# Kernel optimization log

Measured on AMD Instinct MI355X. Metric: run time of the kernel, lower is better.

The kernel has to match this reference:

```python
"""One inference step of a hybrid decoder trunk (Hymba-style parallel head groups).

Each layer: h = RMSNorm(x); ONE combined input projection h @ w_in whose columns are
partitioned into
  - RWKV-7 group (6 heads x 64): r, k, v, decay low-rank input, in-context-rate low-rank input
    (token-shifted with a learned per-column lerp to the previous token's projected row),
  - stick-breaking attention group (6 heads x 64): q, k, v (no positional encoding),
  - memory cross-attention group (4 heads x 64): q (keys/values come from RMSNorm(mem)),
  - SiLU gate path of the full mixing width (one gate per branch width).
Branch outputs (each times its SiLU gate) are concatenated -> ONE output projection ->
residual add. After the layer stack: final RMSNorm.

Inputs:
  x_prompt (BATCH, SEQ, D_MODEL), mem_prompt (BATCH, 256, D_MODEL),
  x_sample (DEC_BATCH, DEC_SEQ, D_MODEL),
  cache_sb_k, cache_sb_v (DEPTH, N_POOL, PAGE_SIZE, SB_HEADS, HEAD_DIM)  paged stick-breaking K/V,
  page_table (DEC_BATCH, N_PAGES) int32,
  state_wkv (DEPTH, DEC_BATCH, RWKV_HEADS, HEAD_DIM, HEAD_DIM)  RWKV-7 matrix state [value, key],
  state_shift (DEPTH, DEC_BATCH, RWKV_COLS)  previous token's projected RWKV columns,
  cache_mem_k, cache_mem_v (DEPTH, DEC_BATCH, N_MEM, X_HEADS, HEAD_DIM)  memory K/V,
  then the weights.
Output tuple:
  y_prompt (BATCH, SEQ, D_MODEL), y_sample (DEC_BATCH, DEC_SEQ, D_MODEL),
  new_sb_k_prompt, new_sb_v_prompt (DEPTH, BATCH, SEQ, SB_HEADS, HEAD_DIM),
  new_wkv_prompt (DEPTH, BATCH, RWKV_HEADS, HEAD_DIM, HEAD_DIM),
  new_shift_prompt (DEPTH, BATCH, RWKV_COLS),
  new_mem_k_prompt, new_mem_v_prompt (DEPTH, BATCH, N_MEM, X_HEADS, HEAD_DIM),
  new_sb_k_sample, new_sb_v_sample (DEPTH, DEC_BATCH, DEC_SEQ, SB_HEADS, HEAD_DIM),
  new_wkv_sample (DEPTH, DEC_BATCH, RWKV_HEADS, HEAD_DIM, HEAD_DIM),
  new_shift_sample (DEPTH, DEC_BATCH, RWKV_COLS).
"""
import math, functools
import jax, jax.numpy as jnp
from jax import lax


D_MODEL = 1024
BATCH = 4
SEQ = 4096
DEPTH = 1
DEC_BATCH = 32
DEC_SEQ = 1
PAST_LEN = 16384
PAGE_SIZE = 128

HEAD_DIM = 64
RWKV_HEADS = 6
SB_HEADS = 6
X_HEADS = 4
N_MEM = 256
RWKV_W = RWKV_HEADS * HEAD_DIM
SB_W = SB_HEADS * HEAD_DIM
X_W = X_HEADS * HEAD_DIM
D_MIX = RWKV_W + SB_W + X_W
LORA_W = 64
LORA_A = 64
RWKV_COLS = 3 * RWKV_W + LORA_W + LORA_A
SB_COLS = 3 * SB_W
GATE_COLS = D_MIX
D_IN = RWKV_COLS + SB_COLS + X_W + GATE_COLS
Q_BLOCK = 128
NORM_EPS = 1e-6
GN_EPS = 64e-5
DECAY_SCALE = math.exp(-0.5)
ATTN_SCALE = HEAD_DIM ** -0.5
SB_BIAS_INIT = -8.0


def rmsnorm(x, g):
    xf = x.astype(jnp.float32)
    y = xf * lax.rsqrt(jnp.mean(xf * xf, axis=-1, keepdims=True) + NORM_EPS)
    return (y * g.astype(jnp.float32)).astype(x.dtype)


def split_heads(t, h):
    return t.reshape(t.shape[:-1] + (h, HEAD_DIM))


def rwkv7_branch(p_rw, prev_row, s0, mu_shift, w0, w_lora_b, a0, a_lora_b, k_k, k_a, r_k, lnx_g, lnx_b):
    """RWKV-7 time mixing, per-token recurrence. p_rw (B,T,RWKV_COLS), prev_row (B,RWKV_COLS),
    s0 (B,H,N,N). Returns output (B,T,RWKV_W), final state, last projected row."""
    f32 = jnp.float32
    pf = p_rw.astype(f32)
    prev = jnp.concatenate([prev_row.astype(f32)[:, None, :], pf[:, :-1]], axis=1)
    xs = pf + (prev - pf) * mu_shift.astype(f32)
    r, k, v, xw, xa = jnp.split(xs, [RWKV_W, 2 * RWKV_W, 3 * RWKV_W, 3 * RWKV_W + LORA_W], axis=-1)
    log_w = -DECAY_SCALE * jax.nn.sigmoid(w0.astype(f32) + jnp.tanh(xw) @ w_lora_b.astype(f32))
    a = jax.nn.sigmoid(a0.astype(f32) + xa @ a_lora_b.astype(f32))
    kk = split_heads(k * k_k.astype(f32), RWKV_HEADS)
    kk = kk * lax.rsqrt(jnp.maximum(jnp.sum(kk * kk, axis=-1, keepdims=True), 1e-12))
    k = k * (1.0 + (a - 1.0) * k_a.astype(f32))
    r, k, v, w, a = [split_heads(t, RWKV_HEADS) for t in (r, k, v, jnp.exp(log_w), a)]

    def step(S, inp):
        r_t, w_t, k_t, v_t, kk_t, a_t = inp
        s_kk = jnp.einsum('bhvk,bhk->bhv', S, kk_t)
        S = (S * w_t[:, :, None, :]
             - s_kk[..., None] * (kk_t * a_t)[:, :, None, :]
             + v_t[..., None] * k_t[:, :, None, :])
        return S, jnp.einsum('bhvk,bhk->bhv', S, r_t)

    seq = tuple(jnp.moveaxis(t, 1, 0) for t in (r, w, k, v, kk, a))
    s_fin, o = lax.scan(step, s0.astype(f32), seq)
    o = jnp.moveaxis(o, 0, 1)
    mean = jnp.mean(o, axis=-1, keepdims=True)
    var = jnp.mean(jnp.square(o - mean), axis=-1, keepdims=True)
    o = (o - mean) * lax.rsqrt(var + GN_EPS)
    o = o.reshape(o.shape[:2] + (RWKV_W,)) * lnx_g.astype(f32) + lnx_b.astype(f32)
    bonus = jnp.sum(r * k * r_k.astype(f32), axis=-1, keepdims=True) * v
    o = o + bonus.reshape(o.shape)
    return o.astype(p_rw.dtype), s_fin.astype(s0.dtype), p_rw[:, -1]


def sb_attend(q, k, v, bias, q_pos, k_pos):
    """Stick-breaking attention. q (B,Tq,H,D), k/v (B,Tk,H,D), bias (H,). Strictly causal (s < t).
    z = q.k/sqrt(d) + bias_h; A[t,s] = sigmoid(z_ts) * prod_{s<j<t} (1 - sigmoid(z_tj)), in log space."""
    z = jnp.einsum('bqhd,bkhd->bhqk', q, k, preferred_element_type=jnp.float32) * ATTN_SCALE
    z = z + bias.astype(jnp.float32)[None, :, None, None]
    mask = k_pos[None, :] < q_pos[:, None]
    log_not = jnp.where(mask, jax.nn.log_sigmoid(-z), 0.0)
    after = lax.cumsum(log_not, axis=3, reverse=True) - log_not
    A = jnp.where(mask, jnp.exp(jax.nn.log_sigmoid(z) + after), 0.0)
    o = jnp.einsum('bhqk,bkhd->bqhd', A, v.astype(jnp.float32))
    return o.astype(q.dtype)


def sb_prompt(q, k, v, bias):
    B, T = q.shape[0], q.shape[1]
    nb = T // Q_BLOCK
    qb = jnp.moveaxis(q.reshape(B, nb, Q_BLOCK, SB_HEADS, HEAD_DIM), 1, 0)
    k_pos = jnp.arange(T)

    def blk(args):
        q_i, i = args
        q_pos = i * Q_BLOCK + jnp.arange(Q_BLOCK)
        return sb_attend(q_i, k, v, bias, q_pos, k_pos)

    o = lax.map(blk, (qb, jnp.arange(nb)))
    return jnp.moveaxis(o, 0, 1).reshape(B, T, SB_W)


def sb_sample(q, k, v, bias, past_k, past_v):
    B, T = q.shape[0], q.shape[1]
    P = past_k.shape[1]
    k_all = jnp.concatenate([past_k.astype(k.dtype), k], axis=1)
    v_all = jnp.concatenate([past_v.astype(v.dtype), v], axis=1)
    q_pos = P + jnp.arange(T)
    k_pos = jnp.arange(P + T)
    return sb_attend(q, k_all, v_all, bias, q_pos, k_pos).reshape(B, T, SB_W)


def memory_kv(mem, g, wk, wv):
    h = rmsnorm(mem, g)
    return split_heads(h @ wk, X_HEADS), split_heads(h @ wv, X_HEADS)


def cross_attend(q, mk, mv):
    s = jnp.einsum('bqhd,bmhd->bhqm', q, mk, preferred_element_type=jnp.float32) * ATTN_SCALE
    p = jax.nn.softmax(s, axis=-1)
    o = jnp.einsum('bhqm,bmhd->bqhd', p, mv.astype(jnp.float32))
    return o.reshape(o.shape[:2] + (X_W,)).astype(q.dtype)


def mixer_layer(x, prev_row, s0, mem_k, mem_v, sb_fn, norm_g, w_in, sb_bias, rw, w_out):
    h = rmsnorm(x, norm_g)
    p = h @ w_in
    p_rw, p_sb, p_xq, p_gate = jnp.split(
        p, [RWKV_COLS, RWKV_COLS + SB_COLS, RWKV_COLS + SB_COLS + X_W], axis=-1)
    o_rw, s_fin, last_row = rwkv7_branch(p_rw, prev_row, s0, *rw)
    q, k, v = [split_heads(t, SB_HEADS) for t in jnp.split(p_sb, 3, axis=-1)]
    o_sb = sb_fn(q, k, v, sb_bias)
    o_x = cross_attend(split_heads(p_xq, X_HEADS), mem_k, mem_v)
    o = jnp.concatenate([o_rw, o_sb, o_x], axis=-1) * jax.nn.silu(p_gate)
    return x + o @ w_out, s_fin, last_row, k, v


def setup_inputs(seed: int = 0) -> dict:
    key = jax.random.key(seed)
    ks = jax.random.split(key, 32)
    f32 = jnp.float32
    n_pages = PAST_LEN // PAGE_SIZE
    n_pool = (DEC_BATCH * n_pages * 5) // 4

    def nrm(k, shape, scale):
        return jax.random.normal(k, shape, f32) * scale

    return {
        "x_prompt": nrm(ks[0], (BATCH, SEQ, D_MODEL), 1.0),
        "mem_prompt": nrm(ks[1], (BATCH, N_MEM, D_MODEL), 1.0),
        "x_sample": nrm(ks[2], (DEC_BATCH, DEC_SEQ, D_MODEL), 1.0),
        "cache_sb_k": nrm(ks[3], (DEPTH, n_pool, PAGE_SIZE, SB_HEADS, HEAD_DIM), 1.0),
        "cache_sb_v": nrm(ks[4], (DEPTH, n_pool, PAGE_SIZE, SB_HEADS, HEAD_DIM), 1.0),
        "page_table": jax.random.permutation(ks[5], n_pool)[:DEC_BATCH * n_pages]
                      .reshape(DEC_BATCH, n_pages).astype(jnp.int32),
        "state_wkv": nrm(ks[6], (DEPTH, DEC_BATCH, RWKV_HEADS, HEAD_DIM, HEAD_DIM), 0.3),
        "state_shift": nrm(ks[7], (DEPTH, DEC_BATCH, RWKV_COLS), 1.0),
        "cache_mem_k": nrm(ks[8], (DEPTH, DEC_BATCH, N_MEM, X_HEADS, HEAD_DIM), 1.0),
        "cache_mem_v": nrm(ks[9], (DEPTH, DEC_BATCH, N_MEM, X_HEADS, HEAD_DIM), 1.0),
        "norm_g": 1.0 + nrm(ks[10], (DEPTH, D_MODEL), 0.02),
        "w_in": nrm(ks[11], (DEPTH, D_MODEL, D_IN), D_MODEL ** -0.5),
        "sb_bias": SB_BIAS_INIT + nrm(ks[27], (DEPTH, SB_HEADS), 0.3),
        "mu_shift": jax.random.uniform(ks[12], (DEPTH, RWKV_COLS), f32, 0.1, 0.9),
        "w0": nrm(ks[13], (DEPTH, RWKV_W), 0.5),
        "w_lora_b": nrm(ks[14], (DEPTH, LORA_W, RWKV_W), LORA_W ** -0.5),
        "a0": nrm(ks[15], (DEPTH, RWKV_W), 0.3),
        "a_lora_b": nrm(ks[16], (DEPTH, LORA_A, RWKV_W), LORA_A ** -0.5),
        "k_k": 0.85 + nrm(ks[17], (DEPTH, RWKV_W), 0.05),
        "k_a": 1.0 + nrm(ks[18], (DEPTH, RWKV_W), 0.05),
        "r_k": nrm(ks[19], (DEPTH, RWKV_HEADS, HEAD_DIM), 0.1),
        "lnx_g": 1.0 + nrm(ks[20], (DEPTH, RWKV_W), 0.02),
        "lnx_b": nrm(ks[21], (DEPTH, RWKV_W), 0.02),
        "mem_norm_g": 1.0 + nrm(ks[22], (DEPTH, D_MODEL), 0.02),
        "w_mem_k": nrm(ks[23], (DEPTH, D_MODEL, X_W), D_MODEL ** -0.5),
        "w_mem_v": nrm(ks[24], (DEPTH, D_MODEL, X_W), D_MODEL ** -0.5),
        "w_out": nrm(ks[25], (DEPTH, D_MIX, D_MODEL), D_MIX ** -0.5),
        "final_norm_g": 1.0 + nrm(ks[26], (D_MODEL,), 0.02),
    }


def reference(x_prompt, mem_prompt, x_sample, cache_sb_k, cache_sb_v, page_table,
              state_wkv, state_shift, cache_mem_k, cache_mem_v,
              norm_g, w_in, sb_bias, mu_shift, w0, w_lora_b, a0, a_lora_b, k_k, k_a, r_k,
              lnx_g, lnx_b, mem_norm_g, w_mem_k, w_mem_v, w_out, final_norm_g):
    n_pages = page_table.shape[1]
    b_p = x_prompt.shape[0]
    b_s = x_sample.shape[0]
    xp, xs = x_prompt, x_sample
    sbk_p, sbv_p, wkv_p, sh_p, mk_p_l, mv_p_l = [], [], [], [], [], []
    sbk_s, sbv_s, wkv_s, sh_s = [], [], [], []
    for l in range(DEPTH):
        rw = (mu_shift[l], w0[l], w_lora_b[l], a0[l], a_lora_b[l], k_k[l], k_a[l], r_k[l],
              lnx_g[l], lnx_b[l])
        mk_p, mv_p = memory_kv(mem_prompt, mem_norm_g[l], w_mem_k[l], w_mem_v[l])
        xp, s_p, last_p, k_p, v_p = mixer_layer(
            xp, jnp.zeros((b_p, RWKV_COLS), xp.dtype),
            jnp.zeros((b_p, RWKV_HEADS, HEAD_DIM, HEAD_DIM), state_wkv.dtype),
            mk_p, mv_p, sb_prompt, norm_g[l], w_in[l], sb_bias[l], rw, w_out[l])
        sbk_p.append(k_p); sbv_p.append(v_p); wkv_p.append(s_p); sh_p.append(last_p)
        mk_p_l.append(mk_p); mv_p_l.append(mv_p)
        past_k = cache_sb_k[l][page_table].reshape(b_s, n_pages * PAGE_SIZE, SB_HEADS, HEAD_DIM)
        past_v = cache_sb_v[l][page_table].reshape(b_s, n_pages * PAGE_SIZE, SB_HEADS, HEAD_DIM)
        sb_fn = functools.partial(sb_sample, past_k=past_k, past_v=past_v)
        xs, s_s, last_s, k_s, v_s = mixer_layer(
            xs, state_shift[l], state_wkv[l], cache_mem_k[l], cache_mem_v[l], sb_fn,
            norm_g[l], w_in[l], sb_bias[l], rw, w_out[l])
        sbk_s.append(k_s); sbv_s.append(v_s); wkv_s.append(s_s); sh_s.append(last_s)
    y_prompt = rmsnorm(xp, final_norm_g)
    y_sample = rmsnorm(xs, final_norm_g)
    return (y_prompt, y_sample,
            jnp.stack(sbk_p), jnp.stack(sbv_p), jnp.stack(wkv_p), jnp.stack(sh_p),
            jnp.stack(mk_p_l), jnp.stack(mv_p_l),
            jnp.stack(sbk_s), jnp.stack(sbv_s), jnp.stack(wkv_s), jnp.stack(sh_s))
```

## Files before the change

kernel.hip:

```cpp
#include <hip/hip_runtime.h>
#include <cstdio>
#include <cstdint>

#ifndef MK_REP
#define MK_REP -1
#endif
#define NREP(id) ((MK_REP) == (id) ? 2 : 1)
#ifndef MK_N_LAUNCHES
#define MK_N_LAUNCHES 1
#endif

constexpr int DM = 1024, NB = 4, SEQ = 4096, NTOK = NB * SEQ, DB = 32, NPAGES = 128, PAGE = 128;
constexpr int HD = 64, RH = 6, SH = 6, XH = 4, NMEM = 256;
constexpr int RW = 384, SBW = 384, XW = 256, RCOLS = 1280, DIN = 3712;
constexpr int NTK = NTOK + DB;
constexpr int ROWS_P = 16640;
constexpr int MEMROW0 = 16640;
constexpr int MROWS1 = 17664;
constexpr int NB1 = 4352;
constexpr float LOG2E = 1.4426950408889634f, QSCALE = 0.125f * 1.4426950408889634f;
constexpr float NORM_EPS = 1e-6f, GN_EPS = 64e-5f, DECAY_SCALE = 0.60653065971263342f;

constexpr size_t OUT_Y_P = 0;
constexpr size_t OUT_Y_S = OUT_Y_P + (size_t)NTOK * DM;
constexpr size_t OUT_SBK_P = OUT_Y_S + (size_t)DB * DM;
constexpr size_t OUT_SBV_P = OUT_SBK_P + (size_t)NTOK * SBW;
constexpr size_t OUT_WKV_P = OUT_SBV_P + (size_t)NTOK * SBW;
constexpr size_t OUT_SHIFT_P = OUT_WKV_P + (size_t)NB * RH * HD * HD;
constexpr size_t OUT_MK_P = OUT_SHIFT_P + (size_t)NB * RCOLS;
constexpr size_t OUT_MV_P = OUT_MK_P + (size_t)NB * NMEM * XW;
constexpr size_t OUT_SBK_S = OUT_MV_P + (size_t)NB * NMEM * XW;
constexpr size_t OUT_SBV_S = OUT_SBK_S + (size_t)DB * SBW;
constexpr size_t OUT_WKV_S = OUT_SBV_S + (size_t)DB * SBW;
constexpr size_t OUT_SHIFT_S = OUT_WKV_S + (size_t)DB * RH * HD * HD;
constexpr size_t OUT_END = OUT_SHIFT_S + (size_t)DB * RCOLS;

constexpr size_t al256(size_t x) { return (x + 255) & ~(size_t)255; }
constexpr size_t WS_BAR = 0;
constexpr size_t WS_A1 = 16384;
constexpr size_t WS_BT1 = WS_A1 + al256((size_t)MROWS1 * DM * 2);
constexpr size_t WS_BT2 = WS_BT1 + al256((size_t)NB1 * DM * 2);
constexpr size_t WS_PRW = WS_BT2 + al256((size_t)DM * DM * 2);
constexpr size_t WS_QB = WS_PRW + al256((size_t)ROWS_P * RCOLS * 2);
constexpr size_t WS_KB = WS_QB + al256((size_t)ROWS_P * SBW * 2);
constexpr size_t WS_VB = WS_KB + al256((size_t)ROWS_P * SBW * 2);
constexpr size_t WS_XQ = WS_VB + al256((size_t)ROWS_P * SBW * 2);
constexpr size_t WS_GATE = WS_XQ + al256((size_t)ROWS_P * XW * 2);
constexpr int RSB_BLK = 388;
constexpr size_t WS_RSB = WS_GATE + al256((size_t)ROWS_P * DM * 2);
constexpr size_t WS_ORAW = WS_RSB + al256((size_t)NTK * RH * RSB_BLK * 4);
constexpr size_t WS_O = WS_ORAW + al256((size_t)NTK * RW * 4);
constexpr size_t WS_YUN = WS_O + al256((size_t)ROWS_P * DM * 2);
constexpr size_t WS_DPART = WS_YUN + al256((size_t)ROWS_P * DM * 4);
constexpr size_t WS_DL = WS_DPART + al256((size_t)DB * NPAGES * SH * HD * 4);
constexpr size_t WS_LFRAG = WS_DL + al256((size_t)DB * NPAGES * SH * 4);
constexpr size_t WS_END = WS_LFRAG + al256((size_t)2 * 2 * 6 * 4 * 2 * 64 * 16);

constexpr int LDS_STAGE = 131072;
constexpr int LDS_CTL = 155648;
constexpr int LDS_BYTES = LDS_CTL + 1024;

typedef unsigned short bf16_t;

#define XB_TMO      128
#define XB_XCNT(j)  (256  + 64 * (j))
#define XB_XSUB(j)  (1280 + 64 * (j))
#define XB_XGEN(j)  (2304 + 64 * (j))
#define XB_TOP      3328
#define XB_TOPGEN   3392
#define XCD_BAR_WORDS 3456
#define XB_SPIN_CAP (1u << 18)
#define LAS __attribute__((address_space(3)))

__device__ __forceinline__ unsigned xb_ld(unsigned* p)              { return __hip_atomic_load(p, __ATOMIC_RELAXED, __HIP_MEMORY_SCOPE_AGENT); }
__device__ __forceinline__ unsigned xb_add(unsigned* p, unsigned v) { return __hip_atomic_fetch_add(p, v, __ATOMIC_RELAXED, __HIP_MEMORY_SCOPE_AGENT); }
__device__ __forceinline__ unsigned xb_xcc_id() { return (unsigned)__builtin_amdgcn_s_getreg((3 << 11) | 20) & 0xFu; }
#define XB_SPIN(cond, bar) do { unsigned _sp = 0; while (cond) { __builtin_amdgcn_s_sleep(1); \
    if ((++_sp & 255u) == 0u) { if (xb_ld(&(bar)[XB_TMO])) break; if (_sp > XB_SPIN_CAP) { atomicAdd(&(bar)[XB_TMO], 1u); break; } } } } while (0)

struct XcdBarrier {
    unsigned* bar; unsigned x;
    volatile LAS unsigned* st;
};
__device__ __forceinline__ XcdBarrier xcd_barrier_post(unsigned* bar, volatile LAS unsigned* st) {
    XcdBarrier b; b.bar = bar; b.x = xb_xcc_id(); b.st = st;
    if (threadIdx.x == 0) (void)xb_add(&bar[XB_XCNT(b.x)], 1u);
    return b;
}
__device__ __forceinline__ void xcd_barrier_complete(unsigned* bar, unsigned x, unsigned& nloc, unsigned& nx) {
    const unsigned G = gridDim.x * gridDim.y * gridDim.z;
    unsigned sum, cnt, mine, sp = 0u;
    for (;;) {
        sum = 0u; cnt = 0u; mine = 0u;
#pragma unroll
        for (unsigned j = 0; j < 16; ++j) { const unsigned c = xb_ld(&bar[XB_XCNT(j)]); sum += c; cnt += (c > 0u) ? 1u : 0u; mine = (j == x) ? c : mine; }
        if (sum == G) break;
        __builtin_amdgcn_s_sleep(1);
        if ((++sp & 255u) == 0u) { if (xb_ld(&bar[XB_TMO])) break; if (sp > XB_SPIN_CAP) { atomicAdd(&bar[XB_TMO], 1u); break; } }
    }
    nloc = mine > 0u ? mine : 1u; nx = cnt > 0u ? cnt : 1u;
}
__device__ __forceinline__ void xcd_barrier(const XcdBarrier& b) {
    asm volatile("s_waitcnt vmcnt(0)" ::: "memory");
    __syncthreads();
    if (threadIdx.x == 0) {
        unsigned* bar = b.bar;
        __builtin_amdgcn_s_waitcnt(0);
        unsigned nloc = b.st[0], nx = b.st[1];
        if (nloc == 0u) { xcd_barrier_complete(bar, b.x, nloc, nx); b.st[0] = nloc; b.st[1] = nx; }
        const unsigned old = xb_add(&bar[XB_XSUB(b.x)], 1u);
        const unsigned gen = old / nloc;
        if (old + 1u == (gen + 1u) * nloc) {
            __builtin_amdgcn_fence(__ATOMIC_RELEASE, "agent");
            asm volatile("s_waitcnt vmcnt(0)" ::: "memory");
            const unsigned og = xb_add(&bar[XB_TOP], 1u);
            const unsigned tg = og / nx;
            if (og + 1u == (tg + 1u) * nx) xb_add(&bar[XB_TOPGEN], 1u);
            else XB_SPIN(xb_ld(&bar[XB_TOPGEN]) == tg, bar);
            __builtin_amdgcn_fence(__ATOMIC_ACQUIRE, "agent");
            xb_add(&bar[XB_XGEN(b.x)], 1u);
            asm volatile("s_waitcnt vmcnt(0)" ::: "memory");
        } else {
            XB_SPIN(xb_ld(&bar[XB_XGEN(b.x)]) == gen, bar);
            __builtin_amdgcn_fence(__ATOMIC_ACQUIRE, "agent");
            asm volatile("s_waitcnt vmcnt(0)" ::: "memory");
        }
    }
    __syncthreads();
}

namespace pg8 {
#define PG8_LAS __attribute__((address_space(3)))
typedef short bf16x8 __attribute__((ext_vector_type(8)));
typedef float f32x4 __attribute__((ext_vector_type(4)));
typedef unsigned u32x4 __attribute__((ext_vector_type(4)));
constexpr int BM = 256, BK = 64, HALF = 128, HTB = HALF * BK * 2, STAGE_BYTES = 8 * HTB, NXCD = 8, WGM = 8;

__host__ __device__ __forceinline__ int lds_byte(int r, int c) { const int st = (r >> 4) * 2 + (c >> 5), rr = r & 15, cc = c & 31, ob = rr * 64 + cc * 2; return st * 1024 + (ob ^ (((ob >> 9) & 1) << 5)); }
__host__ __device__ __forceinline__ void stage_rc(int b, int& R, int& C) { const int st = b / 1024, sb = b % 1024, swz = sb ^ (((sb >> 9) & 1) << 5); R = (st >> 1) * 16 + swz / 64; C = (st & 1) * 32 + (swz % 64) / 2; }
__host__ __device__ __forceinline__ int perm32(int rho) { const int n = rho >> 4, i = rho & 15; return 8 * (i >> 2) + 4 * n + (i & 3); }

struct Unit { int pm, pn; };
struct Gemm { const bf16_t* A; const bf16_t* Bt; int M, N, K; };

struct GridOrder {
    int nM, nN, nmain, nextra, xm0, xn0, xnn, G, c;
    __device__ void init(int nM_, int nN_, int nextra_, int xm0_, int xn0_, int xnn_, int G_, int c_) { nM = nM_; nN = nN_; nmain = nM_ * nN_; nextra = nextra_; xm0 = xm0_; xn0 = xn0_; xnn = xnn_; G = G_; c = c_; }
    __device__ bool next(int i, Unit& u) const {
        const int L = i * G + c; if (L >= nmain + nextra) return false;
        if (L >= nmain) { const int e = L - nmain; u.pm = xm0 + e / xnn; u.pn = xn0 + e % xnn; return true; }
        const int wgid = L;
        const int nig = WGM * nN, gid = wgid / nig, fm = gid * WGM, gsz = (nM - fm) < WGM ? (nM - fm) : WGM;
        u.pm = fm + ((wgid % nig) % gsz); u.pn = (wgid % nig) / gsz; return true;
    }
    __device__ __forceinline__ void a_ready(const Unit&) const {}
    __device__ __forceinline__ void done(const Unit&) const {}
};

template <class Epi, class Sched>
__device__ __forceinline__ void gemm_phase(PG8_LAS unsigned char* lds, const Gemm g, const Sched& S, const Epi& E) {
    const int tid = threadIdx.x, wid = __builtin_amdgcn_readfirstlane(tid >> 6), lane = tid & 63, wr = wid >> 2, wc = wid & 3, fr = lane & 15, fq = lane >> 4;
    const int K = g.K, nt = K / BK;
    unsigned voffA[2], voffB[2];
#pragma unroll
    for (int i = 0; i < 2; ++i) { int R, C; stage_rc(tid * 16 + i * 8192, R, C); const int Rb = Epi::PERM ? ((R & ~31) + perm32(R & 31)) : R;
        voffA[i] = (unsigned)(R * K + C) * 2u; voffB[i] = (unsigned)(Rb * K + C) * 2u; }
    const size_t kstep = (size_t)(BK * 2);
    const size_t hstep = (size_t)HALF * K * 2;
    const size_t tstep = 2 * hstep;
    const unsigned ldsw = (unsigned)wid * 1024u;
    const int aoff = lds_byte(wr * 64 + fr, fq * 8), boff = lds_byte(wc * 32 + fr, fq * 8);
#define PG8_SA(b, h) (((b) * 2 + (h)) * HTB)
#define PG8_SB(b, h) ((4 + (b) * 2 + (h)) * HTB)
#define PG8_STAGE(bufoff, gbase, voff) do { _Pragma("unroll") for (int _i = 0; _i < 2; ++_i) \
        __builtin_amdgcn_global_load_lds((const unsigned*)((const char*)(gbase) + (voff)[_i]), (PG8_LAS unsigned*)(lds + (bufoff) + ldsw + _i * 8192), 16, 0, 0); } while (0)
#define PG8_LDA(dst, b, h) do { _Pragma("unroll") for (int m = 0; m < 4; ++m) _Pragma("unroll") for (int k = 0; k < 2; ++k) dst[m][k] = *(const PG8_LAS bf16x8*)(lds + PG8_SA(b, h) + aoff + m * 2048 + k * 1024); } while (0)
#define PG8_LDB(dst, b, h) do { _Pragma("unroll") for (int n = 0; n < 2; ++n) _Pragma("unroll") for (int k = 0; k < 2; ++k) dst[n][k] = *(const PG8_LAS bf16x8*)(lds + PG8_SB(b, h) + boff + n * 2048 + k * 1024); } while (0)
#define PG8_MMA(ai, bj, At, Bt) do { __builtin_amdgcn_s_setprio(1); _Pragma("unroll") for (int m = 0; m < 4; ++m) _Pragma("unroll") for (int n = 0; n < 2; ++n) _Pragma("unroll") for (int k = 0; k < 2; ++k) \
        acc[ai][bj][m][n] = __builtin_amdgcn_mfma_f32_16x16x32_bf16(Bt[n][k], At[m][k], acc[ai][bj][m][n], 0, 0, 0); __builtin_amdgcn_s_setprio(0); } while (0)
#define PG8_WAIT_V(n) asm volatile("s_waitcnt vmcnt(" #n ")" ::: "memory")
#define PG8_WAIT_L(n) asm volatile("s_waitcnt lgkmcnt(" #n ")" ::: "memory")
#define PG8_BAR __builtin_amdgcn_s_barrier()
#define PG8_SCHED __builtin_amdgcn_sched_barrier(0)
    Unit cur, nxt; int ui = 0;
    if (!S.next(0, cur)) return;
    f32x4 acc[2][2][4][2];
#pragma unroll
    for (int a = 0; a < 2; ++a)
#pragma unroll
        for (int b = 0; b < 2; ++b)
#pragma unroll
            for (int m = 0; m < 4; ++m)
#pragma unroll
                for (int n = 0; n < 2; ++n) acc[a][b][m][n] = (f32x4){0.f, 0.f, 0.f, 0.f};
    bf16x8 At[4][2], B0[2][2], B1[2][2];
    const char* cA = (const char*)g.A + (size_t)cur.pm * tstep; const char* cB = (const char*)g.Bt + (size_t)cur.pn * tstep;
    S.a_ready(cur);
    PG8_STAGE(PG8_SB(0, 0), cB, voffB); PG8_STAGE(PG8_SA(0, 0), cA, voffA); PG8_STAGE(PG8_SB(0, 1), cB + hstep, voffB); PG8_STAGE(PG8_SA(0, 1), cA + hstep, voffA);
    if (wr == 1) PG8_BAR;
    PG8_WAIT_V(4); PG8_BAR;
    PG8_STAGE(PG8_SB(1, 0), cB + kstep, voffB); PG8_STAGE(PG8_SA(1, 0), cA + kstep, voffA); PG8_STAGE(PG8_SB(1, 1), cB + hstep + kstep, voffB);
    PG8_WAIT_V(6); PG8_BAR;
    for (;;) {
        const bool has_next = S.next(ui + 1, nxt);
        const char* nA = has_next ? (const char*)g.A + (size_t)nxt.pm * tstep : cA; const char* nB = has_next ? (const char*)g.Bt + (size_t)nxt.pn * tstep : cB;
        for (int t = 0; t < nt; t += 2) {
            const bool last = (t == nt - 2);
            const char* a1 = cA + (size_t)(t + 1) * kstep;
            const char* a2 = last ? nA : cA + (size_t)(t + 2) * kstep; const char* b2 = last ? nB : cB + (size_t)(t + 2) * kstep;
            const char* a3 = a2 + kstep; const char* b3 = b2 + kstep;
            if (last && has_next) S.a_ready(nxt);
            PG8_LDB(B0, 0, 0); PG8_SCHED; PG8_LDA(At, 0, 0); PG8_STAGE(PG8_SA(1, 1), a1 + hstep, voffA);
            PG8_WAIT_L(8); PG8_BAR; PG8_WAIT_L(0); PG8_MMA(0, 0, At, B0); PG8_BAR; PG8_SCHED;
            PG8_LDB(B1, 0, 1); PG8_STAGE(PG8_SB(0, 0), b2, voffB);
            PG8_BAR; PG8_WAIT_L(0); PG8_MMA(0, 1, At, B1); PG8_BAR;
            PG8_LDA(At, 0, 1); PG8_STAGE(PG8_SA(0, 0), a2, voffA);
            PG8_BAR; PG8_WAIT_L(0); PG8_MMA(1, 0, At, B0); PG8_BAR; PG8_SCHED;
            PG8_STAGE(PG8_SB(0, 1), b2 + hstep, voffB);
            PG8_WAIT_V(6); PG8_BAR; PG8_MMA(1, 1, At, B1); PG8_BAR;
            PG8_LDB(B0, 1, 0); PG8_SCHED; PG8_LDA(At, 1, 0); PG8_STAGE(PG8_SA(0, 1), a2 + hstep, voffA);
            PG8_WAIT_L(8); PG8_BAR; PG8_WAIT_L(0); PG8_MMA(0, 0, At, B0); PG8_BAR; PG8_SCHED;
            PG8_LDB(B1, 1, 1); PG8_STAGE(PG8_SB(1, 0), b3, voffB);
            PG8_BAR; PG8_WAIT_L(0); PG8_MMA(0, 1, At, B1); PG8_BAR;
            PG8_LDA(At, 1, 1); PG8_STAGE(PG8_SA(1, 0), a3, voffA);
            PG8_BAR; PG8_WAIT_L(0); PG8_MMA(1, 0, At, B0); PG8_BAR; PG8_SCHED;
            PG8_STAGE(PG8_SB(1, 1), b3 + hstep, voffB);
            PG8_WAIT_V(6); PG8_BAR; PG8_MMA(1, 1, At, B1); PG8_BAR;
        }
        E(acc, cur, wr, wc, fr, fq); S.done(cur);
        if (!has_next) break;
#pragma unroll
        for (int a = 0; a < 2; ++a)
#pragma unroll
            for (int b = 0; b < 2; ++b)
#pragma unroll
                for (int m = 0; m < 4; ++m)
#pragma unroll
                    for (int n = 0; n < 2; ++n) acc[a][b][m][n] = (f32x4){0.f, 0.f, 0.f, 0.f};
        cur = nxt; cA = nA; cB = nB; ++ui;
    }
    PG8_WAIT_V(0);
    if (wr == 0) PG8_BAR;
    PG8_BAR;
#undef PG8_SA
#undef PG8_SB
#undef PG8_STAGE
#undef PG8_LDA
#undef PG8_LDB
#undef PG8_MMA
#undef PG8_WAIT_V
#undef PG8_WAIT_L
#undef PG8_BAR
#undef PG8_SCHED
}
}

typedef float f32x4 __attribute__((ext_vector_type(4)));
__device__ __forceinline__ float bf2f(bf16_t b) { return __uint_as_float(((unsigned)b) << 16); }
__device__ __forceinline__ bf16_t f2bf(float f) { unsigned u = __float_as_uint(f); u += 0x7FFFu + ((u >> 16) & 1u); return (bf16_t)(u >> 16); }
typedef __bf16 bf16x2_t __attribute__((ext_vector_type(2)));
typedef float f32x2_t __attribute__((ext_vector_type(2)));
__device__ __forceinline__ unsigned pack2(float lo, float hi) { const f32x2_t v = {lo, hi}; return __builtin_bit_cast(unsigned, __builtin_convertvector(v, bf16x2_t)); }
__device__ __forceinline__ float wave_sum(float v) {
#pragma unroll
    for (int o = 32; o >= 1; o >>= 1) v += __shfl_xor(v, o);
    return v;
}
__device__ __forceinline__ float wave_max(float v) {
#pragma unroll
    for (int o = 32; o >= 1; o >>= 1) v = fmaxf(v, __shfl_xor(v, o));
    return v;
}
template <int CTRL> __device__ __forceinline__ float dpp_f(float x) { return __builtin_bit_cast(float, __builtin_amdgcn_update_dpp(0, __builtin_bit_cast(int, x), CTRL, 0xF, 0xF, true)); }
__device__ __forceinline__ float sum16(float v) {
    v += dpp_f<0xB1>(v);
    v += dpp_f<0x4E>(v);
    v += dpp_f<0x124>(v);
    v += dpp_f<0x128>(v);
    return v;
}
__device__ __forceinline__ float wave_sum_fast(float v) {
    v = sum16(v);
    { const auto s = __builtin_amdgcn_permlane16_swap(__float_as_uint(v), __float_as_uint(v), false, false); v = __uint_as_float(s[0]) + __uint_as_float(s[1]); }
    { const auto s = __builtin_amdgcn_permlane32_swap(__float_as_uint(v), __float_as_uint(v), false, false); v = __uint_as_float(s[0]) + __uint_as_float(s[1]); }
    return v;
}
__device__ __forceinline__ float sigmoidf_(float x) { return 1.f / (1.f + __expf(-x)); }
__device__ __forceinline__ float softplusf_(float z) { return fmaxf(z, 0.f) + log1pf(__expf(-fabsf(z))); }
__device__ __forceinline__ float softplus2_(float z2) { return fmaxf(z2, 0.f) + log1pf(exp2f(-fabsf(z2))) * LOG2E; }

struct Params {
    const float *x_prompt, *mem_prompt, *x_sample, *cache_k, *cache_v; const int* page_table;
    const float *state_wkv, *state_shift, *cmem_k, *cmem_v, *norm_g, *w_in, *sb_bias, *mu_shift, *w0, *w_lora_b, *a0, *a_lora_b, *k_k, *k_a, *r_k,
        *lnx_g, *lnx_b, *mem_norm_g, *w_mem_k, *w_mem_v, *w_out, *final_norm_g;
    float* out; unsigned char* ws;
    int ph_lo, ph_hi;
};

struct EpiG1 {
    static constexpr bool PERM = true;
    bf16_t* prw; bf16_t *qb, *kb, *vb, *xq, *gate; float* out;
    __device__ __forceinline__ void operator()(const pg8::f32x4 (&acc)[2][2][4][2], const pg8::Unit& u, int wr, int wc, int fr, int fq) const {
        if (u.pm >= 65) {
            float* dst = out + (u.pn == 15 ? OUT_MK_P : OUT_MV_P);
#pragma unroll
            for (int ai = 0; ai < 2; ++ai)
#pragma unroll
                for (int m = 0; m < 4; ++m) { const int row = (u.pm - 65) * 256 + ai * 128 + wr * 64 + m * 16 + fr;
#pragma unroll
                    for (int bj = 0; bj < 2; ++bj) { const int col = bj * 128 + wc * 32 + 8 * fq;
                        *(pg8::f32x4*)(dst + (size_t)row * 256 + col) = acc[ai][bj][m][0]; *(pg8::f32x4*)(dst + (size_t)row * 256 + col + 4) = acc[ai][bj][m][1]; } }
            return;
        }
#pragma unroll
        for (int bj = 0; bj < 2; ++bj) {
            const int cb = u.pn * 256 + bj * 128;
            if (cb >= DIN) continue;
#pragma unroll
            for (int ai = 0; ai < 2; ++ai)
#pragma unroll
                for (int m = 0; m < 4; ++m) { const int row = u.pm * 256 + ai * 128 + wr * 64 + m * 16 + fr;
                    if (row >= NTK) continue;
                    const int col = cb + wc * 32 + 8 * fq; const pg8::f32x4 v0 = acc[ai][bj][m][0], v1 = acc[ai][bj][m][1];
                    if (cb < 1280) {
                        *(uint4*)(prw + (size_t)row * RCOLS + col) = make_uint4(pack2(v0[0], v0[1]), pack2(v0[2], v0[3]), pack2(v1[0], v1[1]), pack2(v1[2], v1[3]));
                        if (row >= NTOK) { float* e = out + OUT_SHIFT_S + (size_t)(row - NTOK) * RCOLS + col; *(pg8::f32x4*)e = v0; *(pg8::f32x4*)(e + 4) = v1; }
                        else if ((row & (SEQ - 1)) == SEQ - 1) { float* e = out + OUT_SHIFT_P + (size_t)(row >> 12) * RCOLS + col; *(pg8::f32x4*)e = v0; *(pg8::f32x4*)(e + 4) = v1; }
                    } else if (cb < 1664) {
                        *(uint4*)(qb + (size_t)row * SBW + (col - 1280)) = make_uint4(pack2(v0[0] * QSCALE, v0[1] * QSCALE), pack2(v0[2] * QSCALE, v0[3] * QSCALE), pack2(v1[0] * QSCALE, v1[1] * QSCALE), pack2(v1[2] * QSCALE, v1[3] * QSCALE));
                    } else if (cb < 2048) {
                        const int c2 = col - 1664;
                        *(uint4*)(kb + (size_t)row * SBW + c2) = make_uint4(pack2(v0[0], v0[1]), pack2(v0[2], v0[3]), pack2(v1[0], v1[1]), pack2(v1[2], v1[3]));
                        float* e = row < NTOK ? out + OUT_SBK_P + (size_t)row * SBW + c2 : out + OUT_SBK_S + (size_t)(row - NTOK) * SBW + c2; *(pg8::f32x4*)e = v0; *(pg8::f32x4*)(e + 4) = v1;
                    } else if (cb < 2432) {
                        const int c2 = col - 2048;
                        *(uint4*)(vb + (size_t)row * SBW + c2) = make_uint4(pack2(v0[0], v0[1]), pack2(v0[2], v0[3]), pack2(v1[0], v1[1]), pack2(v1[2], v1[3]));
                        float* e = row < NTOK ? out + OUT_SBV_P + (size_t)row * SBW + c2 : out + OUT_SBV_S + (size_t)(row - NTOK) * SBW + c2; *(pg8::f32x4*)e = v0; *(pg8::f32x4*)(e + 4) = v1;
                    } else if (cb < 2688) {
                        *(uint4*)(xq + (size_t)row * XW + (col - 2432)) = make_uint4(pack2(v0[0] * QSCALE, v0[1] * QSCALE), pack2(v0[2] * QSCALE, v0[3] * QSCALE), pack2(v1[0] * QSCALE, v1[1] * QSCALE), pack2(v1[2] * QSCALE, v1[3] * QSCALE));
                    } else {
                        *(uint4*)(gate + (size_t)row * DM + (col - 2688)) = make_uint4(pack2(v0[0] * sigmoidf_(v0[0]), v0[1] * sigmoidf_(v0[1])), pack2(v0[2] * sigmoidf_(v0[2]), v0[3] * sigmoidf_(v0[3])),
                                                                                    pack2(v1[0] * sigmoidf_(v1[0]), v1[1] * sigmoidf_(v1[1])), pack2(v1[2] * sigmoidf_(v1[2]), v1[3] * sigmoidf_(v1[3])));
                    }
                }
        }
    }
};
struct EpiG2 {
    static constexpr bool PERM = true;
    const float* xp; const float* xs; float* yun;
    __device__ __forceinline__ void operator()(const pg8::f32x4 (&acc)[2][2][4][2], const pg8::Unit& u, int wr, int wc, int fr, int fq) const {
#pragma unroll
        for (int ai = 0; ai < 2; ++ai) {
            pg8::f32x4 xv[4][2][2];
#pragma unroll
            for (int m = 0; m < 4; ++m) { const size_t ro = (size_t)(u.pm * 256 + ai * 128 + wr * 64 + m * 16 + fr) * DM;
#pragma unroll
                for (int bj = 0; bj < 2; ++bj) { const int col = u.pn * 256 + bj * 128 + wc * 32 + 8 * fq;
                    xv[m][bj][0] = *(const pg8::f32x4*)(xp + ro + col); xv[m][bj][1] = *(const pg8::f32x4*)(xp + ro + col + 4); } }
#pragma unroll
            for (int m = 0; m < 4; ++m) { const size_t ro = (size_t)(u.pm * 256 + ai * 128 + wr * 64 + m * 16 + fr) * DM;
#pragma unroll
                for (int bj = 0; bj < 2; ++bj) { const int col = u.pn * 256 + bj * 128 + wc * 32 + 8 * fq;
                    *(pg8::f32x4*)(yun + ro + col) = acc[ai][bj][m][0] + xv[m][bj][0]; *(pg8::f32x4*)(yun + ro + col + 4) = acc[ai][bj][m][1] + xv[m][bj][1]; } }
        }
    }
};


typedef short prep_bf16x8 __attribute__((ext_vector_type(8)));
typedef float prep_f32x4 __attribute__((ext_vector_type(4)));
__device__ __forceinline__ void split8(const float (&x)[8], prep_bf16x8& hi, prep_bf16x8& lo) {
    unsigned h[4], l[4];
#pragma unroll
    for (int q = 0; q < 4; ++q) { h[q] = pack2(x[2 * q], x[2 * q + 1]);
        const float r0 = x[2 * q] - __uint_as_float(h[q] << 16), r1 = x[2 * q + 1] - __uint_as_float(h[q] & 0xffff0000u); l[q] = pack2(r0, r1); }
    typedef unsigned u4 __attribute__((ext_vector_type(4)));
    const u4 hv = {h[0], h[1], h[2], h[3]}, lv = {l[0], l[1], l[2], l[3]};
    hi = __builtin_bit_cast(prep_bf16x8, hv); lo = __builtin_bit_cast(prep_bf16x8, lv);
}
__device__ __forceinline__ void p0_prologue(const Params& P, float* lds) {
    const int tid = threadIdx.x, lane = tid & 63, wave = tid >> 6;
    bf16_t* A1 = (bf16_t*)(P.ws + WS_A1); bf16_t* Bt1 = (bf16_t*)(P.ws + WS_BT1); bf16_t* Bt2 = (bf16_t*)(P.ws + WS_BT2);
    const int gw = blockIdx.x * 8 + wave, nw = gridDim.x * 8;
    for (int r0 = gw; r0 < MROWS1; r0 += 2 * nw) {
        const float* srcs[2]; const float* gs[2]; bf16_t* dsts[2]; bool live[2];
#pragma unroll
        for (int q = 0; q < 2; ++q) { const int r = r0 + q * nw; live[q] = r < MROWS1; const int rr = live[q] ? r : 0;
            dsts[q] = A1 + (size_t)rr * DM; srcs[q] = nullptr; gs[q] = P.norm_g;
            if (rr < NTOK) srcs[q] = P.x_prompt + (size_t)rr * DM;
            else if (rr < NTK) srcs[q] = P.x_sample + (size_t)(rr - NTOK) * DM;
            else if (rr >= MEMROW0) { srcs[q] = P.mem_prompt + (size_t)(rr - MEMROW0) * DM; gs[q] = P.mem_norm_g; } }
        float4 x[2][4]; float ss[2] = {0.f, 0.f};
#pragma unroll
        for (int q = 0; q < 2; ++q)
#pragma unroll
            for (int j = 0; j < 4; ++j) x[q][j] = (live[q] && srcs[q]) ? *(const float4*)(srcs[q] + 4 * lane + 256 * j) : make_float4(0.f, 0.f, 0.f, 0.f);
#pragma unroll
        for (int q = 0; q < 2; ++q) {
#pragma unroll
            for (int j = 0; j < 4; ++j) ss[q] += x[q][j].x * x[q][j].x + x[q][j].y * x[q][j].y + x[q][j].z * x[q][j].z + x[q][j].w * x[q][j].w;
            ss[q] = wave_sum_fast(ss[q]); }
#pragma unroll
        for (int q = 0; q < 2; ++q) { if (!live[q]) continue;
            const float rs = rsqrtf(ss[q] * (1.f / DM) + NORM_EPS);
#pragma unroll
            for (int j = 0; j < 4; ++j) { const float4 gg = *(const float4*)(gs[q] + 4 * lane + 256 * j);
                uint2 w; w.x = pack2(x[q][j].x * rs * gg.x, x[q][j].y * rs * gg.y); w.y = pack2(x[q][j].z * rs * gg.z, x[q][j].w * rs * gg.w);
                *(uint2*)(dsts[q] + 4 * lane + 256 * j) = w; } }
    }
    for (int i = blockIdx.x * 512 + tid; i < 128 * DM / 4; i += gridDim.x * 512) *(uint2*)(Bt1 + (size_t)DIN * DM + (size_t)i * 4) = make_uint2(0u, 0u);
    {
        float* tl = lds + wave * (64 * 65);
        for (int task = gw; task < 1312; task += nw) {
            const float* src; int ld; bf16_t* dst; int k0;
            if (task < 928) { const int kt = task / 58, nt = task % 58; src = P.w_in + (size_t)kt * 64 * DIN + nt * 64; ld = DIN; dst = Bt1 + (size_t)(nt * 64) * DM; k0 = kt * 64; }
            else if (task < 992) { const int e = task - 928, kt = e / 4, nt = e % 4; src = P.w_mem_k + (size_t)kt * 64 * XW + nt * 64; ld = XW; dst = Bt1 + (size_t)(3840 + nt * 64) * DM; k0 = kt * 64; }
            else if (task < 1056) { const int e = task - 992, kt = e / 4, nt = e % 4; src = P.w_mem_v + (size_t)kt * 64 * XW + nt * 64; ld = XW; dst = Bt1 + (size_t)(4096 + nt * 64) * DM; k0 = kt * 64; }
            else { const int e = task - 1056, kt = e / 16, nt = e % 16; src = P.w_out + (size_t)kt * 64 * DM + nt * 64; ld = DM; dst = Bt2 + (size_t)(nt * 64) * DM; k0 = kt * 64; }
            float v[64];
#pragma unroll
            for (int i = 0; i < 64; ++i) v[i] = src[(size_t)i * ld + lane];
#pragma unroll
            for (int i = 0; i < 64; ++i) tl[i * 65 + lane] = v[i];
            __builtin_amdgcn_wave_barrier();
#pragma unroll
            for (int q = 0; q < 8; ++q) { const int p = lane + 64 * q, jj = p >> 3, kc = p & 7;
                unsigned w[4];
#pragma unroll
                for (int t = 0; t < 4; ++t) w[t] = pack2(tl[(kc * 8 + 2 * t) * 65 + jj], tl[(kc * 8 + 2 * t + 1) * 65 + jj]);
                *(uint4*)(dst + (size_t)jj * DM + k0 + kc * 8) = make_uint4(w[0], w[1], w[2], w[3]); }
            __builtin_amdgcn_wave_barrier();
        }
    }
    for (int idx = blockIdx.x * 512 + tid; idx < 2 * 6 * 4 * 2 * 64; idx += gridDim.x * 512) {
        const int l = idx & 63, s = (idx >> 6) & 1, nt = (idx >> 7) & 3, w = (idx >> 9) % 6, mt = idx / (512 * 6);
        const float* W = mt ? P.a_lora_b : P.w_lora_b; float x[8];
#pragma unroll
        for (int j = 0; j < 8; ++j) x[j] = W[(size_t)(32 * s + 8 * (l >> 4) + j) * RW + 64 * w + 16 * nt + (l & 15)];
        prep_bf16x8 hi, lo; split8(x, hi, lo);
        prep_bf16x8* LF = (prep_bf16x8*)(P.ws + WS_LFRAG);
        LF[idx] = hi; LF[2 * 6 * 4 * 2 * 64 + idx] = lo;
    }
    __syncthreads();
}

__device__ __forceinline__ void prep_produce(const Params& P, const bf16_t* __restrict__ prw, int ch, float* buf, int j, float mux) {
    constexpr int CT = 8;
    const int tok0 = ch * CT;
    float pv = 0.f;
    if (tok0 < NTOK && (tok0 & (SEQ - 1))) pv = bf2f(prw[(size_t)(tok0 - 1) * RCOLS + 1152 + j]);
    float cur[CT];
#pragma unroll
    for (int tk = 0; tk < CT; ++tk) cur[tk] = bf2f(prw[(size_t)(tok0 + tk) * RCOLS + 1152 + j]);
#pragma unroll
    for (int tk = 0; tk < CT; ++tk) {
        const int tok = tok0 + tk;
        if (tok >= NTOK) pv = P.state_shift[(size_t)(tok - NTOK) * RCOLS + 1152 + j];
        float x = cur[tk] + (pv - cur[tk]) * mux;
        if (j < 64) x = tanhf(x);
        buf[tk * 128 + j] = x;
        pv = cur[tk];
    }
}
__device__ __forceinline__ void p2_rwkv_prep(const Params& P, float* lds) {
    const int tid = threadIdx.x, lane = tid & 63, wave = tid >> 6;
    const bf16_t* prw = (const bf16_t*)(P.ws + WS_PRW);
    float* RSB = (float*)(P.ws + WS_RSB);
    constexpr int CT = 8, NCHK = NTK / CT;
    float* xbuf = lds;
    float* yt = lds + 2 * CT * 128 + wave * (2 * CT * 64);
    float* ot = lds + 2 * CT * 128 + 8 * (2 * CT * 64) + wave * 768;
    prep_bf16x8 wbh[2][4][2], wbl[2][4][2];
    float w0c = 0.f, a0c = 0.f, kkc = 0.f, kac = 0.f, rkc = 0.f, mur = 0.f, muk = 0.f, muv = 0.f, mux = 0.f;
    if (tid < RW) {
        const prep_bf16x8* LF = (const prep_bf16x8*)(P.ws + WS_LFRAG);
#pragma unroll
        for (int mt = 0; mt < 2; ++mt)
#pragma unroll
            for (int nt = 0; nt < 4; ++nt)
#pragma unroll
                for (int s = 0; s < 2; ++s) { const int fi = (((mt * 6 + wave) * 4 + nt) * 2 + s) * 64 + lane; wbh[mt][nt][s] = LF[fi]; wbl[mt][nt][s] = LF[2 * 6 * 4 * 2 * 64 + fi]; }
        w0c = P.w0[tid]; a0c = P.a0[tid]; kkc = P.k_k[tid]; kac = P.k_a[tid]; rkc = P.r_k[tid];
        mur = P.mu_shift[tid]; muk = P.mu_shift[RW + tid]; muv = P.mu_shift[2 * RW + tid];
    } else {
#pragma unroll
        for (int mt = 0; mt < 2; ++mt)
#pragma unroll
            for (int nt = 0; nt < 4; ++nt)
#pragma unroll
                for (int s = 0; s < 2; ++s)
#pragma unroll
                    for (int j = 0; j < 8; ++j) { wbh[mt][nt][s][j] = 0; wbl[mt][nt][s][j] = 0; }
        mux = P.mu_shift[1152 + (tid - RW)];
    }
    int ch = blockIdx.x;
    if (tid >= RW && ch < NCHK) prep_produce(P, prw, ch, xbuf, tid - RW, mux);
    for (int it = 0; ch < NCHK; ch += gridDim.x, ++it) {
        const int tok0 = ch * CT;
        float* bufc = xbuf + (it & 1) * (CT * 128); float* bufn = xbuf + ((it + 1) & 1) * (CT * 128);
        float nr[4], nk[4], nv[4], qr = 0.f, qk = 0.f, qv = 0.f;
        if (tid < RW) {
#pragma unroll
            for (int q = 0; q < 4; ++q) { const bf16_t* p = prw + (size_t)(tok0 + q) * RCOLS + tid; nr[q] = bf2f(p[0]); nk[q] = bf2f(p[RW]); nv[q] = bf2f(p[2 * RW]); }
            if (tok0 < NTOK && (tok0 & (SEQ - 1))) { const bf16_t* p = prw + (size_t)(tok0 - 1) * RCOLS + tid; qr = bf2f(p[0]); qk = bf2f(p[RW]); qv = bf2f(p[2 * RW]); }
        }
        asm volatile("s_waitcnt lgkmcnt(0)" ::: "memory");
        __builtin_amdgcn_s_barrier(); asm volatile("" ::: "memory");
        if (tid >= RW) { if (ch + (int)gridDim.x < NCHK) prep_produce(P, prw, ch + gridDim.x, bufn, tid - RW, mux); }
        else {
            const int c = tid, h = tid >> 6, cc = c & 63;
            {
                prep_bf16x8 ah[2][2], al_[2][2];
#pragma unroll
                for (int mt = 0; mt < 2; ++mt)
#pragma unroll
                    for (int s = 0; s < 2; ++s) { float x[8];
                        const float* xp = bufc + (lane & 7) * 128 + mt * 64 + 32 * s + 8 * (lane >> 4);
                        const float4 x0 = *(const float4*)xp, x1 = *(const float4*)(xp + 4);
                        const bool real = (lane & 15) < CT;
                        x[0] = real ? x0.x : 0.f; x[1] = real ? x0.y : 0.f; x[2] = real ? x0.z : 0.f; x[3] = real ? x0.w : 0.f;
                        x[4] = real ? x1.x : 0.f; x[5] = real ? x1.y : 0.f; x[6] = real ? x1.z : 0.f; x[7] = real ? x1.w : 0.f;
                        split8(x, ah[mt][s], al_[mt][s]); }
#pragma unroll
                for (int mt = 0; mt < 2; ++mt)
#pragma unroll
                    for (int nt = 0; nt < 4; ++nt) { prep_f32x4 acc = {0.f, 0.f, 0.f, 0.f};
#pragma unroll
                        for (int s = 0; s < 2; ++s) {
                            acc = __builtin_amdgcn_mfma_f32_16x16x32_bf16(al_[mt][s], wbh[mt][nt][s], acc, 0, 0, 0);
                            acc = __builtin_amdgcn_mfma_f32_16x16x32_bf16(ah[mt][s], wbl[mt][nt][s], acc, 0, 0, 0);
                            acc = __builtin_amdgcn_mfma_f32_16x16x32_bf16(ah[mt][s], wbh[mt][nt][s], acc, 0, 0, 0); }
                        if ((lane >> 4) < 2) {
#pragma unroll
                            for (int r = 0; r < 4; ++r) yt[(mt * CT + 4 * (lane >> 4) + r) * 64 + 16 * nt + (lane & 15)] = acc[r]; } }
                asm volatile("s_waitcnt lgkmcnt(0)" ::: "memory");
                __builtin_amdgcn_wave_barrier();
            }
#pragma unroll
            for (int tk = 0; tk < CT; ++tk) {
                const int tok = tok0 + tk;
                if (tok >= NTOK) { const float* p = P.state_shift + (size_t)(tok - NTOK) * RCOLS + tid; qr = p[0]; qk = p[RW]; qv = p[2 * RW]; }
                const float cr = nr[tk & 3], ck = nk[tk & 3], cv = nv[tk & 3];
                if (tk + 4 < CT) { const bf16_t* p = prw + (size_t)(tok + 4) * RCOLS + tid; nr[tk & 3] = bf2f(p[0]); nk[tk & 3] = bf2f(p[RW]); nv[tk & 3] = bf2f(p[2 * RW]); }
                const float r = cr + (qr - cr) * mur, kraw = ck + (qk - ck) * muk, v = cv + (qv - cv) * muv;
                qr = cr; qk = ck; qv = cv;
                const float aw = w0c + yt[tk * 64 + cc], aa = a0c + yt[(CT + tk) * 64 + cc];
                float* blk = RSB + ((size_t)tok * RH + h) * RSB_BLK;
                const float w = __expf(-DECAY_SCALE * sigmoidf_(aw)), a = sigmoidf_(aa);
                const float kkv = kraw * kkc;
                const float n2 = wave_sum_fast(kkv * kkv);
                const float kk = kkv * rsqrtf(fmaxf(n2, 1e-12f));
                const float kmod = kraw * (1.f + (a - 1.f) * kac);
                const float rk = wave_sum_fast(r * kmod * rkc);
                const float bb = kk * a;
                const float br = wave_sum_fast(bb * r), kr = wave_sum_fast(kmod * r);
                float* oq = ot + (tk & 1) * 384;
                oq[cc] = kk; oq[64 + cc] = w; oq[128 + cc] = bb; oq[192 + cc] = kmod; oq[256 + cc] = w * r; oq[320 + cc] = v;
                __builtin_amdgcn_wave_barrier();
                *(float4*)(blk + 4 * lane) = *(const float4*)(oq + 4 * lane);
                if (lane < 32) *(float4*)(blk + 256 + 4 * lane) = *(const float4*)(oq + 256 + 4 * lane);
                if (lane == 0) *(float4*)(blk + 384) = make_float4(br, kr, rk, 0.f);
                __builtin_amdgcn_wave_barrier();
            }
            __builtin_amdgcn_wave_barrier();
        }
    }
    __syncthreads();
}

__device__ __forceinline__ void p2_xattn_sample(const Params& P, float* lds) {
    const int tid = threadIdx.x, lane = tid & 63, wave = tid >> 6;
    const bf16_t* xq = (const bf16_t*)(P.ws + WS_XQ); const bf16_t* gate = (const bf16_t*)(P.ws + WS_GATE); bf16_t* O = (bf16_t*)(P.ws + WS_O);
    float* zl = lds + wave * 64; float* part = lds + 512;
    const int c = lane & 15, g = lane >> 4;
    for (int task = (int)blockIdx.x - 128; task >= 0 && task < DB * XH; task += 128) {
        const int b = task >> 2, h = task & 3; const size_t row = NTOK + b;
        const bf16_t* qp = xq + row * XW + h * 64 + 4 * c;
        const float q0 = bf2f(qp[0]), q1 = bf2f(qp[1]), q2 = bf2f(qp[2]), q3 = bf2f(qp[3]);
        const float* Kp = P.cmem_k + (((size_t)b * NMEM + wave * 32) * XH + h) * HD + 4 * c; const float* Vp = P.cmem_v + (((size_t)b * NMEM + wave * 32) * XH + h) * HD + 4 * c;
        __syncthreads();
        float4 k4[8], v4[8];
#pragma unroll
        for (int i = 0; i < 8; ++i) { k4[i] = *(const float4*)(Kp + (size_t)(4 * i + g) * (XH * HD)); v4[i] = *(const float4*)(Vp + (size_t)(4 * i + g) * (XH * HD)); }
#pragma unroll
        for (int i = 0; i < 8; ++i) { float p = q0 * k4[i].x + q1 * k4[i].y + q2 * k4[i].z + q3 * k4[i].w; p = sum16(p); if (c == 0) zl[4 * i + g] = p; }
        asm volatile("s_waitcnt lgkmcnt(0)" ::: "memory");
        __builtin_amdgcn_wave_barrier();
        const float z = zl[lane & 31];
        const float mx = wave_max(z);
        const float p = (lane < 32) ? exp2f(z - mx) : 0.f;
        const float ls = wave_sum_fast(p);
        __builtin_amdgcn_wave_barrier();
        if (lane < 32) zl[lane] = p;
        asm volatile("s_waitcnt lgkmcnt(0)" ::: "memory");
        __builtin_amdgcn_wave_barrier();
        float4 o4 = make_float4(0.f, 0.f, 0.f, 0.f);
#pragma unroll
        for (int i = 0; i < 8; ++i) { const float w = zl[4 * i + g]; o4.x += w * v4[i].x; o4.y += w * v4[i].y; o4.z += w * v4[i].z; o4.w += w * v4[i].w; }
#pragma unroll
        for (int off = 16; off < 64; off <<= 1) { o4.x += __shfl_xor(o4.x, off); o4.y += __shfl_xor(o4.y, off); o4.z += __shfl_xor(o4.z, off); o4.w += __shfl_xor(o4.w, off); }
        if (g == 0) *(float4*)(part + wave * 68 + 4 * c) = o4;
        if (lane == 0) { part[wave * 68 + 64] = mx; part[wave * 68 + 65] = ls; }
        __syncthreads();
        if (wave == 0) {
            float M = part[64];
#pragma unroll
            for (int w = 1; w < 8; ++w) M = fmaxf(M, part[w * 68 + 64]);
            float L = 0.f, o = 0.f;
#pragma unroll
            for (int w = 0; w < 8; ++w) { const float sc = exp2f(part[w * 68 + 64] - M); L += part[w * 68 + 65] * sc; o += part[w * 68 + lane] * sc; }
            O[row * DM + 768 + h * 64 + lane] = f2bf(o / L * bf2f(gate[row * DM + 768 + h * 64 + lane]));
        }
    }
    __syncthreads();
}

constexpr int DEC_NTASK = DB * NPAGES * SH, DEC_LDS_OFF = 144384;
constexpr int QW_SB = 3584, QW_DEC = 3648;
__device__ __forceinline__ void sb_decode_task(const Params& P, float* lds, int task) {
    const int tid = threadIdx.x, lane = tid & 63, wave = tid >> 6;
    const bf16_t* qb = (const bf16_t*)(P.ws + WS_QB);
    float* dpart = (float*)(P.ws + WS_DPART); float* dl = (float*)(P.ws + WS_DL);
    float* zl = lds + DEC_LDS_OFF / 4 + wave * 256; float* wl = zl + 128;
    const int c = lane & 15, g = lane >> 4;
    {
        const int h = task % SH, bj = task / SH, b = bj / NPAGES;
        const int page = P.page_table[bj];
        const float* Kp = P.cache_k + ((size_t)page * PAGE * SH + h) * HD;
        const float* Vp = P.cache_v + ((size_t)page * PAGE * SH + h) * HD;
        const bf16_t* qp = qb + (size_t)(NTOK + b) * SBW + h * 64 + 4 * c;
        const float q0 = bf2f(qp[0]), q1 = bf2f(qp[1]), q2 = bf2f(qp[2]), q3 = bf2f(qp[3]);
        const float bias = P.sb_bias[h] * LOG2E;
        float4 kv[16];
#pragma unroll
        for (int i = 0; i < 16; ++i) kv[i] = *(const float4*)(Kp + (size_t)(4 * i + g) * (SH * HD) + 4 * c);
#pragma unroll
        for (int hb = 0; hb < 2; ++hb) {
            float4 nx[16];
            if (hb == 0) {
#pragma unroll
                for (int i = 0; i < 16; ++i) nx[i] = *(const float4*)(Kp + (size_t)(64 + 4 * i + g) * (SH * HD) + 4 * c);
            } else {
#pragma unroll
                for (int i = 0; i < 16; ++i) nx[i] = *(const float4*)(Vp + (size_t)(4 * i + g) * (SH * HD) + 4 * c);
            }
#pragma unroll
            for (int i = 0; i < 16; ++i) { const int s = 64 * hb + 4 * i + g;
                float part = q0 * kv[i].x + q1 * kv[i].y + q2 * kv[i].z + q3 * kv[i].w; part = sum16(part);
                if (c == 0) zl[s] = part + bias; }
#pragma unroll
            for (int i = 0; i < 16; ++i) kv[i] = nx[i];
        }
        asm volatile("s_waitcnt lgkmcnt(0)" ::: "memory");
        __builtin_amdgcn_wave_barrier();
        const float z0 = zl[2 * lane], z1 = zl[2 * lane + 1];
        const float sp0 = softplus2_(z0), sp1 = softplus2_(z1);
        float incl = sp0 + sp1;
#pragma unroll
        for (int off = 1; off < 64; off <<= 1) { const float t = __shfl_down(incl, off); if (lane + off < 64) incl += t; }
        const float excl = incl - (sp0 + sp1);
        wl[2 * lane] = exp2f(z0 - sp0 - (excl + sp1));
        wl[2 * lane + 1] = exp2f(z1 - sp1 - excl);
        const float Ltot = __shfl(incl, 0);
        asm volatile("s_waitcnt lgkmcnt(0)" ::: "memory");
        __builtin_amdgcn_wave_barrier();
        float4 o4 = make_float4(0.f, 0.f, 0.f, 0.f);
        {
            float4 nx[16];
#pragma unroll
            for (int i = 0; i < 16; ++i) nx[i] = *(const float4*)(Vp + (size_t)(64 + 4 * i + g) * (SH * HD) + 4 * c);
#pragma unroll
            for (int i = 0; i < 16; ++i) { const float w = wl[4 * i + g]; o4.x += w * kv[i].x; o4.y += w * kv[i].y; o4.z += w * kv[i].z; o4.w += w * kv[i].w; }
#pragma unroll
            for (int i = 0; i < 16; ++i) { const float w = wl[64 + 4 * i + g]; o4.x += w * nx[i].x; o4.y += w * nx[i].y; o4.z += w * nx[i].z; o4.w += w * nx[i].w; }
        }
#pragma unroll
        for (int off = 16; off < 64; off <<= 1) { o4.x += __shfl_xor(o4.x, off); o4.y += __shfl_xor(o4.y, off); o4.z += __shfl_xor(o4.z, off); o4.w += __shfl_xor(o4.w, off); }
        if (g == 0) *(float4*)(dpart + (size_t)task * HD + 4 * c) = o4;
        if (lane == 0) dl[task] = Ltot;
        __builtin_amdgcn_wave_barrier();
    }
}

__device__ __forceinline__ void sb_decode_wave_loop(const Params& P, float* lds) {
    unsigned* qd = (unsigned*)(P.ws + WS_BAR) + QW_DEC;
    const int lane = threadIdx.x & 63;
    unsigned nxt = 0u;
    if (lane == 0) nxt = atomicAdd(qd, 2u);
    for (;;) {
        const int t = __builtin_amdgcn_readfirstlane((int)nxt);
        if (t >= DEC_NTASK) break;
        if (lane == 0) nxt = atomicAdd(qd, 2u);
        sb_decode_task(P, lds, t); sb_decode_task(P, lds, t + 1);
    }
}

struct StepIn { float4 kk, w, b, k, wr; float v; float2 sc; };
__device__ __forceinline__ void load_step(StepIn& s, const float* __restrict__ p, int c0, int rl) {
    s.kk = *(const float4*)(p + c0); s.w = *(const float4*)(p + 64 + c0); s.b = *(const float4*)(p + 128 + c0); s.k = *(const float4*)(p + 192 + c0); s.wr = *(const float4*)(p + 256 + c0);
    s.v = p[320 + rl]; s.sc = *(const float2*)(p + 384);
}
__device__ __forceinline__ void scan_step(float4& S, const StepIn& s, float* __restrict__ op) {
    float d1 = S.x * s.kk.x + S.y * s.kk.y + S.z * s.kk.z + S.w * s.kk.w;
    float d2 = S.x * s.wr.x + S.y * s.wr.y + S.z * s.wr.z + S.w * s.wr.w;
    d1 = sum16(d1); d2 = sum16(d2);
    S.x = S.x * s.w.x - d1 * s.b.x + s.v * s.k.x; S.y = S.y * s.w.y - d1 * s.b.y + s.v * s.k.y; S.z = S.z * s.w.z - d1 * s.b.z + s.v * s.k.z; S.w = S.w * s.w.w - d1 * s.b.w + s.v * s.k.w;
    *op = d2 - d1 * s.sc.x + s.v * s.sc.y;
}
__device__ __forceinline__ float scan_step_asm(float4& S, const StepIn& s) {
    float o, d1, d2, t;
    asm volatile(
        "v_mul_f32 %5, %0, %8\n\t"  "v_mul_f32 %6, %0, %12\n\t"
        "v_fmac_f32 %5, %1, %9\n\t" "v_fmac_f32 %6, %1, %13\n\t"
        "v_fmac_f32 %5, %2, %10\n\t" "v_fmac_f32 %6, %2, %14\n\t"
        "v_fmac_f32 %5, %3, %11\n\t" "v_fmac_f32 %6, %3, %15\n\t"
        "v_mul_f32 %0, %0, %16\n\t" "v_mul_f32 %1, %1, %17\n\t"
        "v_add_f32_dpp %5, %5, %5 quad_perm:[1,0,3,2] row_mask:0xf bank_mask:0xf\n\t"
        "v_add_f32_dpp %6, %6, %6 quad_perm:[1,0,3,2] row_mask:0xf bank_mask:0xf\n\t"
        "v_mul_f32 %2, %2, %18\n\t" "v_mul_f32 %3, %3, %19\n\t"
        "v_add_f32_dpp %5, %5, %5 quad_perm:[2,3,0,1] row_mask:0xf bank_mask:0xf\n\t"
        "v_add_f32_dpp %6, %6, %6 quad_perm:[2,3,0,1] row_mask:0xf bank_mask:0xf\n\t"
        "v_fmac_f32 %0, %28, %20\n\t" "v_fmac_f32 %1, %28, %21\n\t"
        "v_add_f32_dpp %5, %5, %5 row_ror:4 row_mask:0xf bank_mask:0xf\n\t"
        "v_add_f32_dpp %6, %6, %6 row_ror:4 row_mask:0xf bank_mask:0xf\n\t"
        "v_fmac_f32 %2, %28, %22\n\t" "v_fmac_f32 %3, %28, %23\n\t"
        "v_add_f32_dpp %5, %5, %5 row_ror:8 row_mask:0xf bank_mask:0xf\n\t"
        "v_add_f32_dpp %6, %6, %6 row_ror:8 row_mask:0xf bank_mask:0xf\n\t"
        "v_mul_f32 %7, %28, %30\n\t"
        "v_fma_f32 %0, -%5, %24, %0\n\t" "v_fma_f32 %1, -%5, %25, %1\n\t" "v_fma_f32 %2, -%5, %26, %2\n\t" "v_fma_f32 %3, -%5, %27, %3\n\t"
        "v_add_f32 %4, %6, %7\n\t"
        "v_fma_f32 %4, -%5, %29, %4\n\t"
        "s_nop 0"
        : "+v"(S.x), "+v"(S.y), "+v"(S.z), "+v"(S.w), "=&v"(o), "=&v"(d1), "=&v"(d2), "=&v"(t)
        : "v"(s.kk.x), "v"(s.kk.y), "v"(s.kk.z), "v"(s.kk.w), "v"(s.wr.x), "v"(s.wr.y), "v"(s.wr.z), "v"(s.wr.w),
          "v"(s.w.x), "v"(s.w.y), "v"(s.w.z), "v"(s.w.w), "v"(s.k.x), "v"(s.k.y), "v"(s.k.z), "v"(s.k.w),
          "v"(s.b.x), "v"(s.b.y), "v"(s.b.z), "v"(s.b.w), "v"(s.v), "v"(s.sc.x), "v"(s.sc.y));
    return o;
}
__device__ __forceinline__ void scan_rows(const Params& P, int tok0, int T, int h, int row0, const float* S0, float* Sout, int lane) {
    const int rl = row0 + (lane >> 4), c0 = (lane & 15) * 4;
    const float* p = (const float*)(P.ws + WS_RSB) + ((size_t)tok0 * RH + h) * RSB_BLK;
    float* op = (float*)(P.ws + WS_ORAW) + (size_t)tok0 * RW + h * 64 + rl;
    constexpr int PST = RH * RSB_BLK;
    float4 S = S0 ? *(const float4*)(S0 + rl * 64 + c0) : make_float4(0.f, 0.f, 0.f, 0.f);
    if (T >= 16) {
        StepIn ring[8];
#pragma unroll
        for (int j = 0; j < 8; ++j) load_step(ring[j], p + (size_t)j * PST, c0, rl);
        for (int t0 = 0; t0 < T - 8; t0 += 8) {
#pragma unroll
            for (int j = 0; j < 8; ++j) { scan_step(S, ring[j], op + (size_t)j * RW); load_step(ring[j], p + (size_t)(8 + j) * PST, c0, rl); }
            p += 8 * PST; op += 8 * RW;
        }
#pragma unroll
        for (int j = 0; j < 8; ++j) scan_step(S, ring[j], op + (size_t)j * RW);
    } else {
        for (int t = 0; t < T; ++t) { StepIn s; load_step(s, p + (size_t)t * PST, c0, rl); scan_step(S, s, op + (size_t)t * RW); }
    }
    *(float4*)(Sout + rl * 64 + c0) = S;
}

constexpr int SCH = 16, SC_NPIECE = SCH * 97, SC_NP64 = (SC_NPIECE + 63) / 64, SC_BUF = 28672, SC_NB = 5;
__device__ __forceinline__ void lds_load_step(StepIn& s, const float* p, int c0, int rl) {
    s.kk = *(const float4*)(p + c0); s.w = *(const float4*)(p + 64 + c0); s.b = *(const float4*)(p + 128 + c0); s.k = *(const float4*)(p + 192 + c0); s.wr = *(const float4*)(p + 256 + c0);
    s.v = p[320 + rl]; s.sc = *(const float2*)(p + 384);
}
#ifndef SC_FREE_WAVES
#define SC_FREE_WAVES 2
#endif
constexpr int SC_CTL_OFF = SC_NB * 28672;
__device__ __forceinline__ void scan_prompt_wave(const Params& P, unsigned char* lds, int b, int h, int quarter) {
    const int tid = threadIdx.x, lane = tid & 63; const int wave = __builtin_amdgcn_readfirstlane(tid >> 6);
    constexpr int PST = RH * RSB_BLK, NCH = SEQ / SCH;
    volatile LAS unsigned* scw = (volatile LAS unsigned*)((LAS unsigned char*)lds + SC_CTL_OFF);
    if (wave == 4) {
        const float* g0 = (const float*)(P.ws + WS_RSB) + ((size_t)(b * SEQ) * RH + h) * RSB_BLK;
        LAS unsigned char* l3 = (LAS unsigned char*)lds;
        int soff[SC_NP64];
#pragma unroll
        for (int j = 0; j < SC_NP64; ++j) { const int i = j * 64 + lane; const int ii = i < SC_NPIECE ? i : SC_NPIECE - 1; soff[j] = (ii / 97) * PST + (ii % 97) * 4; }
        for (int c = 0; c < NCH; ++c) {
            if (c >= SC_NB) {
                for (;;) { const unsigned d0 = scw[1], d1 = scw[2], d2 = scw[3], d3 = scw[4]; const unsigned m01 = d0 < d1 ? d0 : d1, m23 = d2 < d3 ? d2 : d3;
                    if ((m01 < m23 ? m01 : m23) >= (unsigned)(c - SC_NB + 1)) break; __builtin_amdgcn_s_sleep(1); }
            }
            const float* g_ = g0 + (size_t)c * SCH * PST;
#pragma unroll
            for (int j = 0; j < SC_NP64; ++j) {
                if (j * 64 + lane < SC_NPIECE) __builtin_amdgcn_global_load_lds((const unsigned*)(g_ + soff[j]), (LAS unsigned*)(l3 + (c % SC_NB) * SC_BUF + j * 1024), 16, 0, 0);
            }
            if (c >= 1) { asm volatile("s_waitcnt vmcnt(25)" ::: "memory"); if (lane == 0) scw[0] = (unsigned)c; }
        }
        asm volatile("s_waitcnt vmcnt(0)" ::: "memory");
        if (lane == 0) scw[0] = (unsigned)NCH;
    } else if (wave < 4) {
        const int rl = quarter * 16 + wave * 4 + (lane >> 4), cl = lane & 15, c0 = cl * 4;
        float* op = (float*)(P.ws + WS_ORAW) + (size_t)(b * SEQ) * RW + h * 64 + rl;
        float4 S = make_float4(0.f, 0.f, 0.f, 0.f);
        while (scw[0] < 1u) __builtin_amdgcn_s_sleep(1);
        asm volatile("" ::: "memory");
        StepIn r[4];
        lds_load_step(r[0], (const float*)lds, c0, rl); lds_load_step(r[1], (const float*)lds + RSB_BLK, c0, rl); lds_load_step(r[2], (const float*)lds + 2 * RSB_BLK, c0, rl);
        for (int c = 0; c < NCH; ++c) {
            const float* bp = (const float*)(lds + (c % SC_NB) * SC_BUF); const float* bpn = (const float*)(lds + ((c + 1) % SC_NB) * SC_BUF);
            float ov = 0.f;
#pragma unroll
            for (int s = 0; s < SCH; ++s) {
                if (s == SCH - 3 && c + 1 < NCH) { while (scw[0] < (unsigned)(c + 2)) __builtin_amdgcn_s_sleep(1); asm volatile("" ::: "memory"); }
                lds_load_step(r[(s + 3) & 3], (s + 3 < SCH) ? bp + (s + 3) * RSB_BLK : bpn + (s + 3 - SCH) * RSB_BLK, c0, rl); __builtin_amdgcn_sched_barrier(0);
                const float o = scan_step_asm(S, r[s & 3]); __builtin_amdgcn_sched_barrier(0);
                ov = (cl == s) ? o : ov;
            }
            op[(size_t)cl * RW] = ov;
            op += (size_t)SCH * RW;
            if (lane == 0) scw[1 + wave] = (unsigned)(c + 1);
        }
        *(float4*)(P.out + OUT_WKV_P + ((size_t)(b * RH + h) * HD + rl) * HD + c0) = S;
    }
}

namespace sba {
typedef short bf16x8 __attribute__((ext_vector_type(8)));
typedef short s16x4 __attribute__((ext_vector_type(4)));
typedef float f32x16 __attribute__((ext_vector_type(16)));
typedef unsigned u32x4 __attribute__((ext_vector_type(4)));
typedef __attribute__((address_space(3))) const unsigned char* lds_cptr;
constexpr int SLOT = 16384;
#define SBA_MFMA(a, b, c) __builtin_amdgcn_mfma_f32_32x32x16_bf16(a, b, c, 0, 0, 0)
__device__ __forceinline__ unsigned cvtpk(float lo, float hi) { return pack2(lo, hi); }
__device__ __forceinline__ bf16x8 pack8(const f32x16& x, int base) {
    u32x4 w; w[0] = cvtpk(x[base], x[base + 1]); w[1] = cvtpk(x[base + 2], x[base + 3]); w[2] = cvtpk(x[base + 4], x[base + 5]); w[3] = cvtpk(x[base + 6], x[base + 7]);
    return __builtin_bit_cast(bf16x8, w);
}
__device__ __forceinline__ int crow(int r, int hi) { return (r & 3) + 8 * (r >> 2) + 4 * hi; }
__device__ __forceinline__ bf16x8 vfrag(lds_cptr p) {
    const s16x4 a = __builtin_bit_cast(s16x4, __builtin_amdgcn_ds_read_tr16_b64_v4i16((__attribute__((address_space(3))) s16x4*)p));
    const s16x4 b = __builtin_bit_cast(s16x4, __builtin_amdgcn_ds_read_tr16_b64_v4i16((__attribute__((address_space(3))) s16x4*)(p + 8 * 64)));
    bf16x8 r; r[0] = a[0]; r[1] = a[1]; r[2] = a[2]; r[3] = a[3]; r[4] = b[0]; r[5] = b[1]; r[6] = b[2]; r[7] = b[3]; return r;
}

template <bool MASK>
__device__ __forceinline__ void tile(lds_cptr kp0, lds_cptr vp0, const bf16x8 (&qr)[4], const f32x16& biasv, const bf16x8& ut0, const bf16x8& ut1, const bf16x8& uon,
                                     f32x16& o0, f32x16& o1, float& R, int kbase, int trel, int hi) {
    f32x16 p0 = biasv, p1 = biasv;
#pragma unroll
    for (int d0 = 0; d0 < 4; ++d0) {
        const bf16x8 ka = *(const __attribute__((address_space(3))) bf16x8*)(kp0 + d0 * 2048);
        const bf16x8 kb = *(const __attribute__((address_space(3))) bf16x8*)(kp0 + d0 * 2048 + 512);
        p0 = SBA_MFMA(ka, qr[d0], p0); p1 = SBA_MFMA(kb, qr[d0], p1);
    }
    f32x16 s0, s1;
#pragma unroll
    for (int r = 0; r < 16; ++r) {
        s0[r] = __builtin_amdgcn_logf(1.f + __builtin_amdgcn_exp2f(p0[r]));
        s1[r] = __builtin_amdgcn_logf(1.f + __builtin_amdgcn_exp2f(p1[r]));
        if (MASK) { const int k0 = kbase + crow(r, hi); if (k0 >= trel) s0[r] = 0.f; if (k0 + 32 >= trel) s1[r] = 0.f; }
    }
    const bf16x8 b00 = pack8(s0, 0), b01 = pack8(s0, 8), b10 = pack8(s1, 0), b11 = pack8(s1, 8);
    f32x16 c0, c1;
#pragma unroll
    for (int r = 0; r < 16; ++r) { c0[r] = p0[r] - R; c1[r] = p1[r] - R; }
    const float top = c0[0];
    c0 = SBA_MFMA(ut0, b00, c0); c0 = SBA_MFMA(ut1, b01, c0); c0 = SBA_MFMA(uon, b10, c0); c0 = SBA_MFMA(uon, b11, c0);
    c1 = SBA_MFMA(ut0, b10, c1); c1 = SBA_MFMA(ut1, b11, c1);
    const float tot_l = top - c0[0];
    const auto sw = __builtin_amdgcn_permlane32_swap(__float_as_uint(tot_l), __float_as_uint(tot_l), false, false);
    const float tot = __uint_as_float(sw[0]);
#pragma unroll
    for (int r = 0; r < 16; ++r) {
        c0[r] = __builtin_amdgcn_exp2f(c0[r]); c1[r] = __builtin_amdgcn_exp2f(c1[r]);
        if (MASK) { const int k0 = kbase + crow(r, hi); if (k0 >= trel) c0[r] = 0.f; if (k0 + 32 >= trel) c1[r] = 0.f; }
    }
    const bf16x8 a00 = pack8(c0, 0), a01 = pack8(c0, 8), a10 = pack8(c1, 0), a11 = pack8(c1, 8);
    o0 = SBA_MFMA(vfrag(vp0 + 0 * 1024), a00, o0); o1 = SBA_MFMA(vfrag(vp0 + 4096 + 0 * 1024), a00, o1);
    o0 = SBA_MFMA(vfrag(vp0 + 1 * 1024), a01, o0); o1 = SBA_MFMA(vfrag(vp0 + 4096 + 1 * 1024), a01, o1);
    o0 = SBA_MFMA(vfrag(vp0 + 2 * 1024), a10, o0); o1 = SBA_MFMA(vfrag(vp0 + 4096 + 2 * 1024), a10, o1);
    o0 = SBA_MFMA(vfrag(vp0 + 3 * 1024), a11, o0); o1 = SBA_MFMA(vfrag(vp0 + 4096 + 3 * 1024), a11, o1);
    R += tot;
}

__device__ __forceinline__ void unit(const Params& P, unsigned char* lds, int b, int h, int qb) {
    const int tid = threadIdx.x, lane = tid & 63, r32 = lane & 31, hi = lane >> 5; const int wid = __builtin_amdgcn_readfirstlane(tid >> 6);
    const bf16_t* Q = (const bf16_t*)(P.ws + WS_QB); const bf16_t* K = (const bf16_t*)(P.ws + WS_KB); const bf16_t* V = (const bf16_t*)(P.ws + WS_VB);
    const bf16_t* gate = (const bf16_t*)(P.ws + WS_GATE); bf16_t* O = (bf16_t*)(P.ws + WS_O);
    const size_t rowbase = (size_t)b * SEQ; const int q0 = qb * 256, NT = (q0 + 256) / 64;
    const int trel = wid * 32 + r32;
    const size_t qrow = rowbase + q0 + trel;
    bf16x8 qr[4];
#pragma unroll
    for (int d0 = 0; d0 < 4; ++d0) qr[d0] = *(const bf16x8*)(Q + qrow * SBW + h * 64 + d0 * 16 + hi * 8);
    const bf16_t* ksrc = K + (rowbase + lane) * SBW + h * 64 + wid * 8;
    const bf16_t* vsrc = V + (rowbase + 16 * (wid & 3) + (lane >> 2)) * SBW + h * 64 + (wid >> 2) * 32 + (lane & 3) * 8;
    LAS unsigned char* l3 = (LAS unsigned char*)lds;
#define SBA_DMA(t, slot) do { __builtin_amdgcn_global_load_lds((const unsigned*)(ksrc + (size_t)(t) * 64 * SBW), (LAS unsigned*)(l3 + (slot) + wid * 1024), 16, 0, 0); \
        __builtin_amdgcn_global_load_lds((const unsigned*)(vsrc + (size_t)(t) * 64 * SBW), (LAS unsigned*)(l3 + (slot) + 8192 + wid * 1024), 16, 0, 0); } while (0)
    const int koff = hi * 1024 + r32 * 16;
    const int voff = 8192 + ((lane >> 4) & 1) * 32 + (lane & 3) * 8 + (4 * hi + ((lane & 15) >> 2)) * 64;
    bf16x8 ut0, ut1, uon;
#pragma unroll
    for (int jj = 0; jj < 8; ++jj) { const int kj = 8 * (jj >> 2) + 4 * hi + (jj & 3);
        ut0[jj] = (kj >= r32) ? (short)0xBF80 : (short)0; ut1[jj] = (16 + kj >= r32) ? (short)0xBF80 : (short)0; uon[jj] = (short)0xBF80; }
    f32x16 biasv; { const float b2 = P.sb_bias[h] * LOG2E;
#pragma unroll
        for (int r = 0; r < 16; ++r) biasv[r] = b2; }
    f32x16 o0, o1;
#pragma unroll
    for (int r = 0; r < 16; ++r) { o0[r] = 0.f; o1[r] = 0.f; }
    float R = 0.f;
    __syncthreads();
    SBA_DMA(NT - 1, ((NT - 1) & 1) * SLOT);
    asm volatile("s_waitcnt vmcnt(0)" ::: "memory");
    __syncthreads();
    for (int t = NT - 1; t >= 0; --t) {
        const int slot = (t & 1) * SLOT;
        if (t > 0) SBA_DMA(t - 1, slot ^ SLOT);
        const int jb = t - (NT - 4);
        const lds_cptr kp0 = (lds_cptr)l3 + slot + koff, vp0 = (lds_cptr)l3 + slot + voff;
        if (jb < 0) tile<false>(kp0, vp0, qr, biasv, ut0, ut1, uon, o0, o1, R, 0, 0, hi);
        else if (64 * jb < wid * 32 + 31) {
            if (64 * jb + 63 >= wid * 32) tile<true>(kp0, vp0, qr, biasv, ut0, ut1, uon, o0, o1, R, 64 * jb, trel, hi);
            else tile<false>(kp0, vp0, qr, biasv, ut0, ut1, uon, o0, o1, R, 0, 0, hi);
        }
        asm volatile("s_waitcnt vmcnt(0)" ::: "memory");
        __syncthreads();
    }
#undef SBA_DMA
    const bf16_t* gr = gate + qrow * DM + 384 + h * 64; bf16_t* orow = O + qrow * DM + 384 + h * 64;
#pragma unroll
    for (int half = 0; half < 2; ++half)
#pragma unroll
        for (int g = 0; g < 4; ++g) { const int d = 32 * half + 8 * g + 4 * hi; const uint2 gt = *(const uint2*)(gr + d);
            const f32x16& o = half ? o1 : o0;
            uint2 w; w.x = cvtpk(o[4 * g] * __uint_as_float(gt.x << 16), o[4 * g + 1] * __uint_as_float(gt.x & 0xffff0000u));
            w.y = cvtpk(o[4 * g + 2] * __uint_as_float(gt.y << 16), o[4 * g + 3] * __uint_as_float(gt.y & 0xffff0000u));
            *(uint2*)(orow + d) = w; }
}
}

__device__ __forceinline__ void p2_xattn_prompt(const Params& P, unsigned char* lds) {
    using namespace sba;
    const int tid = threadIdx.x, lane = tid & 63, r32 = lane & 31, hi = lane >> 5; const int wid = __builtin_amdgcn_readfirstlane(tid >> 6);
    const bf16_t* xq = (const bf16_t*)(P.ws + WS_XQ); const bf16_t* gate = (const bf16_t*)(P.ws + WS_GATE); bf16_t* O = (bf16_t*)(P.ws + WS_O);
    const float* MK = P.out + OUT_MK_P; const float* MV = P.out + OUT_MV_P;
    for (int task = blockIdx.x; task < NB * XH * 16; task += gridDim.x) {
        const int qblk = task & 15, h = (task >> 4) & 3, b = task >> 6;
        __syncthreads();
        for (int it = tid; it < 2048; it += 512) {
            const int key = it & 255, ch = it >> 8;
            const float* s = MK + ((size_t)(b * NMEM + key)) * XW + h * 64 + ch * 8;
            const float4 a = *(const float4*)s, c = *(const float4*)(s + 4);
            *(uint4*)(lds + (key >> 6) * 8192 + ch * 1024 + (key & 63) * 16) = make_uint4(pack2(a.x, a.y), pack2(a.z, a.w), pack2(c.x, c.y), pack2(c.z, c.w));
        }
        for (int it = tid; it < 2048; it += 512) {
            const int pl = it & 3, key = (it >> 2) & 255, ph = it >> 10;
            const float* s = MV + ((size_t)(b * NMEM + key)) * XW + h * 64 + ph * 32 + pl * 8;
            const float4 a = *(const float4*)s, c = *(const float4*)(s + 4);
            *(uint4*)(lds + 32768 + (key >> 6) * 8192 + ph * 4096 + (key & 63) * 64 + pl * 16) = make_uint4(pack2(a.x, a.y), pack2(a.z, a.w), pack2(c.x, c.y), pack2(c.z, c.w));
        }
        __syncthreads();
        const size_t row = (size_t)b * SEQ + qblk * 256 + wid * 32 + r32;
        bf16x8 qr[4];
#pragma unroll
        for (int d0 = 0; d0 < 4; ++d0) qr[d0] = *(const bf16x8*)(xq + row * XW + h * 64 + d0 * 16 + hi * 8);
        f32x16 p[8];
#pragma unroll
        for (int i = 0; i < 8; ++i)
#pragma unroll
            for (int r = 0; r < 16; ++r) p[i][r] = 0.f;
        const lds_cptr kp = (lds_cptr)(LAS unsigned char*)lds + hi * 1024 + r32 * 16;
#pragma unroll
        for (int tl = 0; tl < 4; ++tl)
#pragma unroll
            for (int d0 = 0; d0 < 4; ++d0) {
                const bf16x8 ka = *(const __attribute__((address_space(3))) bf16x8*)(kp + tl * 8192 + d0 * 2048);
                const bf16x8 kb = *(const __attribute__((address_space(3))) bf16x8*)(kp + tl * 8192 + d0 * 2048 + 512);
                p[2 * tl] = SBA_MFMA(ka, qr[d0], p[2 * tl]); p[2 * tl + 1] = SBA_MFMA(kb, qr[d0], p[2 * tl + 1]);
            }
        float m = p[0][0];
#pragma unroll
        for (int i = 0; i < 8; ++i)
#pragma unroll
            for (int r = 0; r < 16; ++r) m = fmaxf(m, p[i][r]);
        { const auto sw = __builtin_amdgcn_permlane32_swap(__float_as_uint(m), __float_as_uint(m), false, false); m = fmaxf(__uint_as_float(sw[0]), __uint_as_float(sw[1])); }
        float l = 0.f;
#pragma unroll
        for (int i = 0; i < 8; ++i)
#pragma unroll
            for (int r = 0; r < 16; ++r) { p[i][r] = __builtin_amdgcn_exp2f(p[i][r] - m); l += p[i][r]; }
        { const auto sw = __builtin_amdgcn_permlane32_swap(__float_as_uint(l), __float_as_uint(l), false, false); l = __uint_as_float(sw[0]) + __uint_as_float(sw[1]); }
        f32x16 o0, o1;
#pragma unroll
        for (int r = 0; r < 16; ++r) { o0[r] = 0.f; o1[r] = 0.f; }
        const lds_cptr vp = (lds_cptr)(LAS unsigned char*)lds + 32768 + ((lane >> 4) & 1) * 32 + (lane & 3) * 8 + (4 * hi + ((lane & 15) >> 2)) * 64;
#pragma unroll
        for (int tl = 0; tl < 4; ++tl)
#pragma unroll
            for (int X = 0; X < 4; ++X) {
                const bf16x8 a = pack8(p[2 * tl + (X >> 1)], (X & 1) * 8);
                o0 = SBA_MFMA(vfrag(vp + tl * 8192 + X * 1024), a, o0); o1 = SBA_MFMA(vfrag(vp + tl * 8192 + 4096 + X * 1024), a, o1);
            }
        const float inv = 1.f / l;
        const bf16_t* gr = gate + row * DM + 768 + h * 64; bf16_t* orow = O + row * DM + 768 + h * 64;
#pragma unroll
        for (int half = 0; half < 2; ++half)
#pragma unroll
            for (int g = 0; g < 4; ++g) { const int d = 32 * half + 8 * g + 4 * hi; const uint2 gt = *(const uint2*)(gr + d);
                const f32x16& o = half ? o1 : o0;
                uint2 w; w.x = pack2(o[4 * g] * inv * __uint_as_float(gt.x << 16), o[4 * g + 1] * inv * __uint_as_float(gt.x & 0xffff0000u));
                w.y = pack2(o[4 * g + 2] * inv * __uint_as_float(gt.y << 16), o[4 * g + 3] * inv * __uint_as_float(gt.y & 0xffff0000u));
                *(uint2*)(orow + d) = w; }
    }
    __syncthreads();
}

__device__ __forceinline__ void p3_scan_and_sb(const Params& P, float* lds) {
    const int tid = threadIdx.x, lane = tid & 63, wave = tid >> 6;
    for (int task = blockIdx.x * 8 + wave; task < DB * RH * 16; task += gridDim.x * 8) {
        const int rg = task & 15, bh = task >> 4, b = bh / RH, h = bh % RH;
        scan_rows(P, NTOK + b, 1, h, rg * 4, P.state_wkv + (size_t)bh * HD * HD, P.out + OUT_WKV_S + (size_t)bh * HD * HD, lane);
    }
    if (blockIdx.x < 96) {
        const int bh = blockIdx.x >> 2, quarter = blockIdx.x & 3, b = bh / RH, h = bh % RH;
        volatile LAS unsigned* scw = (volatile LAS unsigned*)((LAS unsigned char*)lds + SC_CTL_OFF);
        if (tid < 5) scw[tid] = 0u;
        __syncthreads();
        scan_prompt_wave(P, (unsigned char*)lds, b, h, quarter);
        if (wave >= 5 + SC_FREE_WAVES) {
            constexpr unsigned NCHU = SEQ / SCH;
            while (scw[1] < NCHU || scw[2] < NCHU || scw[3] < NCHU || scw[4] < NCHU) __builtin_amdgcn_s_sleep(32);
        }
    } else {
        volatile LAS unsigned* qw = (volatile LAS unsigned*)((LAS unsigned char*)lds + LDS_CTL + 16);
        unsigned* qhead = (unsigned*)(P.ws + WS_BAR) + QW_SB;
        unsigned nxt = 0u;
        if (tid == 0) nxt = atomicAdd(qhead, 1u);
        for (;;) {
            if (tid == 0) qw[0] = nxt;
            __syncthreads();
            const unsigned u = qw[0];
            __syncthreads();
            if (u >= 384u) break;
            if (tid == 0) nxt = atomicAdd(qhead, 1u);
            const int qb = 15 - (int)(u / 24u), bh = (int)(u % 24u);
            sba::unit(P, (unsigned char*)lds, bh / SH, bh % SH, qb);
        }
    }
    sb_decode_wave_loop(P, lds);
    __syncthreads();
}

__device__ __forceinline__ void p4_combine(const Params& P, float* lds) {
    const int tid = threadIdx.x, lane = tid & 63, wave = tid >> 6;
    const float* oraw = (const float*)(P.ws + WS_ORAW); const float* RSB = (const float*)(P.ws + WS_RSB);
    const bf16_t* gate = (const bf16_t*)(P.ws + WS_GATE); bf16_t* O = (bf16_t*)(P.ws + WS_O);
    for (int it = blockIdx.x * 512 + tid; it < NTK * RH * 16; it += gridDim.x * 512) {
        const int c = it & 15, th = it >> 4, h = th % RH, tok = th / RH;
        const size_t o = (size_t)tok * RW + h * 64 + 4 * c;
        const float4 v = *(const float4*)(oraw + o);
        const float mean = sum16(v.x + v.y + v.z + v.w) * (1.f / 64.f);
        const float dx = v.x - mean, dy = v.y - mean, dz = v.z - mean, dw = v.w - mean;
        const float var = sum16(dx * dx + dy * dy + dz * dz + dw * dw) * (1.f / 64.f);
        const float rs = rsqrtf(var + GN_EPS);
        const float4 g = *(const float4*)(P.lnx_g + h * 64 + 4 * c), bb = *(const float4*)(P.lnx_b + h * 64 + 4 * c), vv = *(const float4*)(RSB + ((size_t)tok * RH + h) * RSB_BLK + 320 + 4 * c);
        const float rk = RSB[((size_t)tok * RH + h) * RSB_BLK + 386];
        const uint2 gt = *(const uint2*)(gate + (size_t)tok * DM + h * 64 + 4 * c);
        const float r0 = (dx * rs * g.x + bb.x + rk * vv.x) * __uint_as_float(gt.x << 16), r1 = (dy * rs * g.y + bb.y + rk * vv.y) * __uint_as_float(gt.x & 0xffff0000u);
        const float r2 = (dz * rs * g.z + bb.z + rk * vv.z) * __uint_as_float(gt.y << 16), r3 = (dw * rs * g.w + bb.w + rk * vv.w) * __uint_as_float(gt.y & 0xffff0000u);
        uint2 w; w.x = pack2(r0, r1); w.y = pack2(r2, r3);
        *(uint2*)(O + (size_t)tok * DM + h * 64 + 4 * c) = w;
    }
    const float* dpart = (const float*)(P.ws + WS_DPART); const float* dl = (const float*)(P.ws + WS_DL);
    float* coef = lds + wave * 128;
    for (int task = blockIdx.x * 8 + wave; task < DB * SH; task += gridDim.x * 8) {
        const int b = task / SH, h = task % SH;
        const float L0 = dl[(size_t)(b * NPAGES + 2 * lane) * SH + h], L1 = dl[(size_t)(b * NPAGES + 2 * lane + 1) * SH + h];
        float incl = L0 + L1;
#pragma unroll
        for (int off = 1; off < 64; off <<= 1) { const float t = __shfl_down(incl, off); if (lane + off < 64) incl += t; }
        const float excl = incl - (L0 + L1);
        coef[2 * lane] = exp2f(-(excl + L1)); coef[2 * lane + 1] = exp2f(-excl);
        asm volatile("s_waitcnt lgkmcnt(0)" ::: "memory");
        __builtin_amdgcn_wave_barrier();
        float o = 0.f;
#pragma unroll 16
        for (int j = 0; j < NPAGES; ++j) o += coef[j] * dpart[((size_t)(b * NPAGES + j) * SH + h) * HD + lane];
        const size_t row = NTOK + b;
        O[row * DM + 384 + h * 64 + lane] = f2bf(o * bf2f(gate[row * DM + 384 + h * 64 + lane]));
        __builtin_amdgcn_wave_barrier();
    }
    for (int i = blockIdx.x * 512 + tid; i < (ROWS_P - NTK) * DM / 4; i += gridDim.x * 512) *(uint2*)(O + (size_t)NTK * DM + (size_t)i * 4) = make_uint2(0u, 0u);
}

__device__ __forceinline__ void p5_sample_out(const Params& P) {
    const int tid = threadIdx.x, row = tid >> 4, kq = tid & 15;
    const bf16_t* O = (const bf16_t*)(P.ws + WS_O) + (size_t)(NTOK + row) * DM + kq * 64;
    const bf16_t* Bt2 = (const bf16_t*)(P.ws + WS_BT2);
    float* yun = (float*)(P.ws + WS_YUN);
    for (int cb = blockIdx.x; cb < DM / 4; cb += gridDim.x) {
        float acc[4] = {0.f, 0.f, 0.f, 0.f};
#pragma unroll
        for (int k8 = 0; k8 < 8; ++k8) {
            const uint4 ov = *(const uint4*)(O + k8 * 8); const unsigned oo[4] = {ov.x, ov.y, ov.z, ov.w};
#pragma unroll
            for (int c = 0; c < 4; ++c) { const uint4 wv = *(const uint4*)(Bt2 + (size_t)(cb * 4 + c) * DM + kq * 64 + k8 * 8); const unsigned ww[4] = {wv.x, wv.y, wv.z, wv.w};
#pragma unroll
                for (int j = 0; j < 4; ++j) acc[c] += __uint_as_float(oo[j] << 16) * __uint_as_float(ww[j] << 16) + __uint_as_float(oo[j] & 0xffff0000u) * __uint_as_float(ww[j] & 0xffff0000u); }
        }
#pragma unroll
        for (int c = 0; c < 4; ++c) acc[c] = sum16(acc[c]);
        if (kq == 0) { const size_t o = (size_t)(NTOK + row) * DM + cb * 4; const float4 xv = *(const float4*)(P.x_sample + (size_t)row * DM + cb * 4);
            *(float4*)(yun + o) = make_float4(xv.x + acc[0], xv.y + acc[1], xv.z + acc[2], xv.w + acc[3]); }
    }
}

__device__ __forceinline__ void p6_final_norm(const Params& P) {
    const int tid = threadIdx.x, lane = tid & 63, wave = tid >> 6;
    const float* yun = (const float*)(P.ws + WS_YUN);
    const int gw = blockIdx.x * 8 + wave, nw = gridDim.x * 8;
    for (int r0 = gw; r0 < NTK; r0 += 2 * nw) {
        float4 x[2][4]; float ss[2] = {0.f, 0.f}; bool live[2]; float* dsts[2];
#pragma unroll
        for (int q = 0; q < 2; ++q) { const int r = r0 + q * nw; live[q] = r < NTK; const int rr = live[q] ? r : 0;
            dsts[q] = rr < NTOK ? P.out + OUT_Y_P + (size_t)rr * DM : P.out + OUT_Y_S + (size_t)(rr - NTOK) * DM;
#pragma unroll
            for (int j = 0; j < 4; ++j) x[q][j] = *(const float4*)(yun + (size_t)rr * DM + 4 * lane + 256 * j); }
#pragma unroll
        for (int q = 0; q < 2; ++q) {
#pragma unroll
            for (int j = 0; j < 4; ++j) ss[q] += x[q][j].x * x[q][j].x + x[q][j].y * x[q][j].y + x[q][j].z * x[q][j].z + x[q][j].w * x[q][j].w;
            ss[q] = wave_sum_fast(ss[q]); }
#pragma unroll
        for (int q = 0; q < 2; ++q) { if (!live[q]) continue;
            const float rs = rsqrtf(ss[q] * (1.f / DM) + NORM_EPS);
#pragma unroll
            for (int j = 0; j < 4; ++j) { const float4 gg = *(const float4*)(P.final_norm_g + 4 * lane + 256 * j);
                *(float4*)(dsts[q] + 4 * lane + 256 * j) = make_float4(x[q][j].x * rs * gg.x, x[q][j].y * rs * gg.y, x[q][j].z * rs * gg.z, x[q][j].w * rs * gg.w); } }
    }
}

constexpr int NPHASE = 7;
__global__ void __launch_bounds__(512, 2) mk_fwd(Params P) {
    extern __shared__ __attribute__((aligned(16))) unsigned char lds[];
    volatile LAS unsigned* xbw = (volatile LAS unsigned*)((LAS unsigned char*)lds + LDS_CTL);
    if (threadIdx.x < 4) xbw[threadIdx.x] = 0u;
    __syncthreads();
    XcdBarrier bar; bar.bar = (unsigned*)(P.ws + WS_BAR); bar.x = 0; bar.st = xbw;
#if MK_N_LAUNCHES == 1
    bar = xcd_barrier_post((unsigned*)(P.ws + WS_BAR), xbw);
#endif
    const int lo = P.ph_lo, hi = P.ph_hi;
#define IN(k) (lo <= (k) && (k) < hi)
#define SEAM(k) do { if (IN(k) && IN((k) + 1)) xcd_barrier(bar); } while (0)
    float* ldsf = (float*)lds;
    if (IN(0)) { for (int rep = 0; rep < NREP(0); ++rep) p0_prologue(P, ldsf); }
    SEAM(0);
    if (IN(1)) {
        pg8::Gemm g{(const bf16_t*)(P.ws + WS_A1), (const bf16_t*)(P.ws + WS_BT1), MROWS1, NB1, DM};
        pg8::GridOrder S; S.init(65, 15, 8, 65, 15, 2, (int)gridDim.x, (int)((blockIdx.x % 8) * (gridDim.x / 8) + blockIdx.x / 8));
        EpiG1 E{(bf16_t*)(P.ws + WS_PRW), (bf16_t*)(P.ws + WS_QB), (bf16_t*)(P.ws + WS_KB), (bf16_t*)(P.ws + WS_VB), (bf16_t*)(P.ws + WS_XQ), (bf16_t*)(P.ws + WS_GATE), P.out};
        for (int rep = 0; rep < NREP(1); ++rep) pg8::gemm_phase<EpiG1, pg8::GridOrder>((PG8_LAS unsigned char*)lds, g, S, E);
    }
    SEAM(1);
    if (IN(2)) {
        for (int rep = 0; rep < NREP(20); ++rep) p2_rwkv_prep(P, ldsf);
        for (int rep = 0; rep < NREP(21); ++rep) p2_xattn_prompt(P, lds);
        for (int rep = 0; rep < NREP(22); ++rep) p2_xattn_sample(P, ldsf);
    }
    SEAM(2);
    if (IN(3)) { p3_scan_and_sb(P, ldsf); }
    SEAM(3);
    if (IN(4)) { for (int rep = 0; rep < NREP(4); ++rep) p4_combine(P, ldsf); }
    SEAM(4);
    if (IN(5)) {
        pg8::Gemm g{(const bf16_t*)(P.ws + WS_O), (const bf16_t*)(P.ws + WS_BT2), NTOK, DM, DM};
        pg8::GridOrder S; S.init(64, 4, 0, 0, 0, 1, (int)gridDim.x, (int)((blockIdx.x % 8) * (gridDim.x / 8) + blockIdx.x / 8));
        EpiG2 E{P.x_prompt, P.x_sample, (float*)(P.ws + WS_YUN)};
        for (int rep = 0; rep < NREP(5); ++rep) pg8::gemm_phase<EpiG2, pg8::GridOrder>((PG8_LAS unsigned char*)lds, g, S, E);
        p5_sample_out(P);
    }
    SEAM(5);
    if (IN(6)) { for (int rep = 0; rep < NREP(6); ++rep) p6_final_norm(P); }
#undef IN
#undef SEAM
}

extern "C" void kernel_launch(void* const* d_in, const int* in_sizes, int n_in, void* d_out, int out_size, void* d_ws, size_t ws_size, hipStream_t stream) {
    static int grid = 0;
    if (grid == 0) {
        if (n_in != 28 || (size_t)out_size != OUT_END || ws_size < WS_END) { fprintf(stderr, "kernel_launch: unexpected shapes: n_in %d out %d (want %zu) ws %zu (want %zu)\n", n_in, out_size, (size_t)OUT_END, ws_size, (size_t)WS_END); grid = -1; return; }
        int dev = 0, cus = 0, per_cu = 0;
        if (hipGetDevice(&dev) != hipSuccess || hipDeviceGetAttribute(&cus, hipDeviceAttributeMultiprocessorCount, dev) != hipSuccess) { grid = -1; return; }
        if (hipFuncSetAttribute((const void*)mk_fwd, hipFuncAttributeMaxDynamicSharedMemorySize, LDS_BYTES) != hipSuccess) { fprintf(stderr, "kernel_launch: hipFuncSetAttribute failed\n"); grid = -1; return; }
        if (hipOccupancyMaxActiveBlocksPerMultiprocessor(&per_cu, (const void*)mk_fwd, 512, LDS_BYTES) != hipSuccess || per_cu < 1) fprintf(stderr, "kernel_launch: occupancy query says %d\n", per_cu);
        (void)hipGetLastError();
        grid = cus;
        if (grid % 8 != 0) grid -= grid % 8;
    }
    if (grid < 0) return;
    (void)hipMemsetAsync((char*)d_ws + WS_BAR, 0, 16384, stream);
    Params P{};
    P.x_prompt = (const float*)d_in[0]; P.mem_prompt = (const float*)d_in[1]; P.x_sample = (const float*)d_in[2]; P.cache_k = (const float*)d_in[3]; P.cache_v = (const float*)d_in[4];
    P.page_table = (const int*)d_in[5]; P.state_wkv = (const float*)d_in[6]; P.state_shift = (const float*)d_in[7]; P.cmem_k = (const float*)d_in[8]; P.cmem_v = (const float*)d_in[9];
    P.norm_g = (const float*)d_in[10]; P.w_in = (const float*)d_in[11]; P.sb_bias = (const float*)d_in[12]; P.mu_shift = (const float*)d_in[13]; P.w0 = (const float*)d_in[14];
    P.w_lora_b = (const float*)d_in[15]; P.a0 = (const float*)d_in[16]; P.a_lora_b = (const float*)d_in[17]; P.k_k = (const float*)d_in[18]; P.k_a = (const float*)d_in[19]; P.r_k = (const float*)d_in[20];
    P.lnx_g = (const float*)d_in[21]; P.lnx_b = (const float*)d_in[22]; P.mem_norm_g = (const float*)d_in[23]; P.w_mem_k = (const float*)d_in[24]; P.w_mem_v = (const float*)d_in[25];
    P.w_out = (const float*)d_in[26]; P.final_norm_g = (const float*)d_in[27];
    P.out = (float*)d_out; P.ws = (unsigned char*)d_ws;
#if MK_N_LAUNCHES == 1
    P.ph_lo = 0; P.ph_hi = NPHASE;
    hipLaunchKernelGGL(mk_fwd, dim3(grid), dim3(512), LDS_BYTES, stream, P);
#else
    for (int ph = 0; ph < NPHASE; ++ph) { P.ph_lo = ph; P.ph_hi = ph + 1; hipLaunchKernelGGL(mk_fwd, dim3(grid), dim3(512), LDS_BYTES, stream, P); }
#endif
    const hipError_t le = hipPeekAtLastError();
    if (le != hipSuccess) fprintf(stderr, "kernel_launch: launch failed: %s\n", hipGetErrorName(le));
}
```

Before: 857.5 us.

## Fuse final RMSNorm into output GEMM epilogue and overlap prep with scan

The final RMSNorm moves into the output-projection GEMM epilogue. Per-row partial sums of squares are exchanged across the four column tiles through global memory with a spin counter, and the sample rows are normalised by the last block to finish. This removes the separate final-norm phase, its grid barrier and the round trip through the unnormalised buffer. The barrier between the RWKV prep and the scan/attention phase is replaced by a counter the scan blocks wait on, so cross-attention overlaps prep. Alongside, the stick-breaking attention runs in 4-wave groups with finer work units, decode loads are software-pipelined with width chosen at compile time, prep batches its wave reductions, and one scan term is dropped. The spin waits rely on all blocks being co-resident and could deadlock or stall if they are not.

```diff
diff --git a/kernel.hip b/kernel.hip
--- a/kernel.hip
+++ b/kernel.hip
@@ -36,6 +36,7 @@
 constexpr size_t OUT_END = OUT_SHIFT_S + (size_t)DB * RCOLS;
 
 constexpr size_t al256(size_t x) { return (x + 255) & ~(size_t)255; }
+constexpr int NPREP = 171, QW_PREP_W = 3904;
 constexpr size_t WS_BAR = 0;
 constexpr size_t WS_A1 = 16384;
 constexpr size_t WS_BT1 = WS_A1 + al256((size_t)MROWS1 * DM * 2);
@@ -346,10 +347,16 @@
         }
     }
 };
-struct EpiG2 {
+constexpr int QW_PANEL = 3712, QW_SAMP = 3840;
+struct EpiG2N {
     static constexpr bool PERM = true;
-    const float* xp; const float* xs; float* yun;
-    __device__ __forceinline__ void operator()(const pg8::f32x4 (&acc)[2][2][4][2], const pg8::Unit& u, int wr, int wc, int fr, int fq) const {
+    const float* xp; float* yout; const float* g; unsigned* part; unsigned* ctl; float* lf;
+    __device__ __forceinline__ void operator()(pg8::f32x4 (&acc)[2][2][4][2], const pg8::Unit& u, int wr, int wc, int fr, int fq) const {
+        const int tid = threadIdx.x;
+        pg8::f32x4 gg[2][2];
+#pragma unroll
+        for (int bj = 0; bj < 2; ++bj) { const int col = u.pn * 256 + bj * 128 + wc * 32 + 8 * fq; gg[bj][0] = *(const pg8::f32x4*)(g + col); gg[bj][1] = *(const pg8::f32x4*)(g + col + 4); }
+        if (wr == 0) __builtin_amdgcn_s_barrier();
 #pragma unroll
         for (int ai = 0; ai < 2; ++ai) {
             pg8::f32x4 xv[4][2][2];
@@ -359,11 +366,35 @@
                 for (int bj = 0; bj < 2; ++bj) { const int col = u.pn * 256 + bj * 128 + wc * 32 + 8 * fq;
                     xv[m][bj][0] = *(const pg8::f32x4*)(xp + ro + col); xv[m][bj][1] = *(const pg8::f32x4*)(xp + ro + col + 4); } }
 #pragma unroll
-            for (int m = 0; m < 4; ++m) { const size_t ro = (size_t)(u.pm * 256 + ai * 128 + wr * 64 + m * 16 + fr) * DM;
+            for (int m = 0; m < 4; ++m) { float s = 0.f;
+#pragma unroll
+                for (int bj = 0; bj < 2; ++bj)
+#pragma unroll
+                    for (int n = 0; n < 2; ++n) { acc[ai][bj][m][n] += xv[m][bj][n]; const pg8::f32x4 y = acc[ai][bj][m][n]; s += y[0] * y[0] + y[1] * y[1] + y[2] * y[2] + y[3] * y[3]; }
+                { const auto t = __builtin_amdgcn_permlane16_swap(__float_as_uint(s), __float_as_uint(s), false, false); s = __uint_as_float(t[0]) + __uint_as_float(t[1]); }
+                { const auto t = __builtin_amdgcn_permlane32_swap(__float_as_uint(s), __float_as_uint(s), false, false); s = __uint_as_float(t[0]) + __uint_as_float(t[1]); }
+                if (fq == 0) lf[wc * 256 + ai * 128 + wr * 64 + m * 16 + fr] = s; }
+        }
+        __syncthreads();
+        if (tid < 256) { const float p = (lf[tid] + lf[256 + tid]) + (lf[512 + tid] + lf[768 + tid]);
+            __hip_atomic_store(part + (size_t)(u.pm * 4 + u.pn) * 256 + tid, __float_as_uint(p), __ATOMIC_RELAXED, __HIP_MEMORY_SCOPE_AGENT); }
+        asm volatile("s_waitcnt vmcnt(0)" ::: "memory");
+        __syncthreads();
+        if (tid == 0) { (void)xb_add(ctl + QW_PANEL + u.pm, 1u); XB_SPIN(xb_ld(ctl + QW_PANEL + u.pm) < 4u, ctl); }
+        __syncthreads();
+        if (tid < 256) { float tot = 0.f;
+#pragma unroll
+            for (int pn = 0; pn < 4; ++pn) tot += __uint_as_float(__hip_atomic_load(part + (size_t)(u.pm * 4 + pn) * 256 + tid, __ATOMIC_RELAXED, __HIP_MEMORY_SCOPE_AGENT));
+            lf[1024 + tid] = rsqrtf(tot * (1.f / DM) + NORM_EPS); }
+        __syncthreads();
+#pragma unroll
+        for (int ai = 0; ai < 2; ++ai)
+#pragma unroll
+            for (int m = 0; m < 4; ++m) { const int rl = ai * 128 + wr * 64 + m * 16 + fr; const float rs = lf[1024 + rl]; const size_t ro = (size_t)(u.pm * 256 + rl) * DM;
 #pragma unroll
                 for (int bj = 0; bj < 2; ++bj) { const int col = u.pn * 256 + bj * 128 + wc * 32 + 8 * fq;
-                    *(pg8::f32x4*)(yun + ro + col) = acc[ai][bj][m][0] + xv[m][bj][0]; *(pg8::f32x4*)(yun + ro + col + 4) = acc[ai][bj][m][1] + xv[m][bj][1]; } }
-        }
+                    *(pg8::f32x4*)(yout + ro + col) = acc[ai][bj][m][0] * rs * gg[bj][0]; *(pg8::f32x4*)(yout + ro + col + 4) = acc[ai][bj][m][1] * rs * gg[bj][1]; } }
+        if (wr == 1) __builtin_amdgcn_s_barrier();
     }
 };
 
@@ -496,7 +527,7 @@
     }
     int ch = blockIdx.x;
     if (tid >= RW && ch < NCHK) prep_produce(P, prw, ch, xbuf, tid - RW, mux);
-    for (int it = 0; ch < NCHK; ch += gridDim.x, ++it) {
+    for (int it = 0; ch < NCHK; ch += NPREP, ++it) {
         const int tok0 = ch * CT;
         float* bufc = xbuf + (it & 1) * (CT * 128); float* bufn = xbuf + ((it + 1) & 1) * (CT * 128);
         float nr[4], nk[4], nv[4], qr = 0.f, qk = 0.f, qv = 0.f;
@@ -507,7 +538,7 @@
         }
         asm volatile("s_waitcnt lgkmcnt(0)" ::: "memory");
         __builtin_amdgcn_s_barrier(); asm volatile("" ::: "memory");
-        if (tid >= RW) { if (ch + (int)gridDim.x < NCHK) prep_produce(P, prw, ch + gridDim.x, bufn, tid - RW, mux); }
+        if (tid >= RW) { if (ch + NPREP < NCHK) prep_produce(P, prw, ch + NPREP, bufn, tid - RW, mux); }
         else {
             const int c = tid, h = tid >> 6, cc = c & 63;
             {
@@ -538,7 +569,10 @@
                 __builtin_amdgcn_wave_barrier();
             }
 #pragma unroll
-            for (int tk = 0; tk < CT; ++tk) {
+            for (int tg = 0; tg < CT; tg += 4) {
+            float ekk[4], ew[4], ebb[4], ekm[4], ewr[4], ev[4], ebr[4], ekr[4], erk[4];
+#pragma unroll
+            for (int tk = tg; tk < tg + 4; ++tk) {
                 const int tok = tok0 + tk;
                 if (tok >= NTOK) { const float* p = P.state_shift + (size_t)(tok - NTOK) * RCOLS + tid; qr = p[0]; qk = p[RW]; qv = p[2 * RW]; }
                 const float cr = nr[tk & 3], ck = nk[tk & 3], cv = nv[tk & 3];
@@ -546,22 +580,27 @@
                 const float r = cr + (qr - cr) * mur, kraw = ck + (qk - ck) * muk, v = cv + (qv - cv) * muv;
                 qr = cr; qk = ck; qv = cv;
                 const float aw = w0c + yt[tk * 64 + cc], aa = a0c + yt[(CT + tk) * 64 + cc];
-                float* blk = RSB + ((size_t)tok * RH + h) * RSB_BLK;
                 const float w = __expf(-DECAY_SCALE * sigmoidf_(aw)), a = sigmoidf_(aa);
                 const float kkv = kraw * kkc;
                 const float n2 = wave_sum_fast(kkv * kkv);
                 const float kk = kkv * rsqrtf(fmaxf(n2, 1e-12f));
                 const float kmod = kraw * (1.f + (a - 1.f) * kac);
-                const float rk = wave_sum_fast(r * kmod * rkc);
                 const float bb = kk * a;
-                const float br = wave_sum_fast(bb * r), kr = wave_sum_fast(kmod * r);
+                const float br = wave_sum_fast(bb * r);
+                ekk[tk - tg] = kk; ew[tk - tg] = w; ebb[tk - tg] = bb; ekm[tk - tg] = kmod; ewr[tk - tg] = w * r - kk * br; ev[tk - tg] = v;
+                ebr[tk - tg] = br; ekr[tk - tg] = wave_sum_fast(kmod * r); erk[tk - tg] = wave_sum_fast(r * kmod * rkc);
+            }
+#pragma unroll
+            for (int tk = tg; tk < tg + 4; ++tk) {
+                float* blk = RSB + ((size_t)(tok0 + tk) * RH + h) * RSB_BLK;
                 float* oq = ot + (tk & 1) * 384;
-                oq[cc] = kk; oq[64 + cc] = w; oq[128 + cc] = bb; oq[192 + cc] = kmod; oq[256 + cc] = w * r; oq[320 + cc] = v;
+                oq[cc] = ekk[tk - tg]; oq[64 + cc] = ew[tk - tg]; oq[128 + cc] = ebb[tk - tg]; oq[192 + cc] = ekm[tk - tg]; oq[256 + cc] = ewr[tk - tg]; oq[320 + cc] = ev[tk - tg];
                 __builtin_amdgcn_wave_barrier();
                 *(float4*)(blk + 4 * lane) = *(const float4*)(oq + 4 * lane);
                 if (lane < 32) *(float4*)(blk + 256 + 4 * lane) = *(const float4*)(oq + 256 + 4 * lane);
-                if (lane == 0) *(float4*)(blk + 384) = make_float4(br, kr, rk, 0.f);
+                if (lane == 0) *(float4*)(blk + 384) = make_float4(ebr[tk - tg], ekr[tk - tg], erk[tk - tg], 0.f);
                 __builtin_amdgcn_wave_barrier();
+            }
             }
             __builtin_amdgcn_wave_barrier();
         }
@@ -618,81 +657,87 @@
 
 constexpr int DEC_NTASK = DB * NPAGES * SH, DEC_LDS_OFF = 144384;
 constexpr int QW_SB = 3584, QW_DEC = 3648;
+constexpr int SC_CTL_OFF_FWD = 5 * 28672;
+template <int NB>
 __device__ __forceinline__ void sb_decode_task(const Params& P, float* lds, int task) {
     const int tid = threadIdx.x, lane = tid & 63, wave = tid >> 6;
     const bf16_t* qb = (const bf16_t*)(P.ws + WS_QB);
     float* dpart = (float*)(P.ws + WS_DPART); float* dl = (float*)(P.ws + WS_DL);
     float* zl = lds + DEC_LDS_OFF / 4 + wave * 256; float* wl = zl + 128;
     const int c = lane & 15, g = lane >> 4;
-    {
-        const int h = task % SH, bj = task / SH, b = bj / NPAGES;
-        const int page = P.page_table[bj];
-        const float* Kp = P.cache_k + ((size_t)page * PAGE * SH + h) * HD;
-        const float* Vp = P.cache_v + ((size_t)page * PAGE * SH + h) * HD;
-        const bf16_t* qp = qb + (size_t)(NTOK + b) * SBW + h * 64 + 4 * c;
-        const float q0 = bf2f(qp[0]), q1 = bf2f(qp[1]), q2 = bf2f(qp[2]), q3 = bf2f(qp[3]);
-        const float bias = P.sb_bias[h] * LOG2E;
-        float4 kv[16];
-#pragma unroll
-        for (int i = 0; i < 16; ++i) kv[i] = *(const float4*)(Kp + (size_t)(4 * i + g) * (SH * HD) + 4 * c);
-#pragma unroll
-        for (int hb = 0; hb < 2; ++hb) {
-            float4 nx[16];
-            if (hb == 0) {
-#pragma unroll
-                for (int i = 0; i < 16; ++i) nx[i] = *(const float4*)(Kp + (size_t)(64 + 4 * i + g) * (SH * HD) + 4 * c);
-            } else {
-#pragma unroll
-                for (int i = 0; i < 16; ++i) nx[i] = *(const float4*)(Vp + (size_t)(4 * i + g) * (SH * HD) + 4 * c);
-            }
-#pragma unroll
-            for (int i = 0; i < 16; ++i) { const int s = 64 * hb + 4 * i + g;
-                float part = q0 * kv[i].x + q1 * kv[i].y + q2 * kv[i].z + q3 * kv[i].w; part = sum16(part);
-                if (c == 0) zl[s] = part + bias; }
-#pragma unroll
-            for (int i = 0; i < 16; ++i) kv[i] = nx[i];
-        }
-        asm volatile("s_waitcnt lgkmcnt(0)" ::: "memory");
-        __builtin_amdgcn_wave_barrier();
-        const float z0 = zl[2 * lane], z1 = zl[2 * lane + 1];
-        const float sp0 = softplus2_(z0), sp1 = softplus2_(z1);
-        float incl = sp0 + sp1;
-#pragma unroll
-        for (int off = 1; off < 64; off <<= 1) { const float t = __shfl_down(incl, off); if (lane + off < 64) incl += t; }
-        const float excl = incl - (sp0 + sp1);
-        wl[2 * lane] = exp2f(z0 - sp0 - (excl + sp1));
-        wl[2 * lane + 1] = exp2f(z1 - sp1 - excl);
-        const float Ltot = __shfl(incl, 0);
-        asm volatile("s_waitcnt lgkmcnt(0)" ::: "memory");
-        __builtin_amdgcn_wave_barrier();
-        float4 o4 = make_float4(0.f, 0.f, 0.f, 0.f);
-        {
-            float4 nx[16];
-#pragma unroll
-            for (int i = 0; i < 16; ++i) nx[i] = *(const float4*)(Vp + (size_t)(64 + 4 * i + g) * (SH * HD) + 4 * c);
-#pragma unroll
-            for (int i = 0; i < 16; ++i) { const float w = wl[4 * i + g]; o4.x += w * kv[i].x; o4.y += w * kv[i].y; o4.z += w * kv[i].z; o4.w += w * kv[i].w; }
-#pragma unroll
-            for (int i = 0; i < 16; ++i) { const float w = wl[64 + 4 * i + g]; o4.x += w * nx[i].x; o4.y += w * nx[i].y; o4.z += w * nx[i].z; o4.w += w * nx[i].w; }
-        }
-#pragma unroll
-        for (int off = 16; off < 64; off <<= 1) { o4.x += __shfl_xor(o4.x, off); o4.y += __shfl_xor(o4.y, off); o4.z += __shfl_xor(o4.z, off); o4.w += __shfl_xor(o4.w, off); }
-        if (g == 0) *(float4*)(dpart + (size_t)task * HD + 4 * c) = o4;
-        if (lane == 0) dl[task] = Ltot;
-        __builtin_amdgcn_wave_barrier();
-    }
-}
-
+    constexpr int NBT = 32 / NB;
+    const int h = task % SH, bj = task / SH, b = bj / NPAGES;
+    const int page = P.page_table[bj];
+    const float* Kp = P.cache_k + ((size_t)page * PAGE * SH + h) * HD + 4 * c;
+    const float* Vp = P.cache_v + ((size_t)page * PAGE * SH + h) * HD + 4 * c;
+    const bf16_t* qp = qb + (size_t)(NTOK + b) * SBW + h * 64 + 4 * c;
+    const float q0 = bf2f(qp[0]), q1 = bf2f(qp[1]), q2 = bf2f(qp[2]), q3 = bf2f(qp[3]);
+    const float bias = P.sb_bias[h] * LOG2E;
+    float4 cur[NB], nx[NB];
+#pragma unroll
+    for (int i = 0; i < NB; ++i) cur[i] = *(const float4*)(Kp + (size_t)(4 * i + g) * (SH * HD));
+#pragma unroll
+    for (int kb = 0; kb < NBT; ++kb) {
+        const float* np = (kb + 1 < NBT) ? Kp + (size_t)(4 * NB * (kb + 1)) * (SH * HD) : Vp;
+#pragma unroll
+        for (int i = 0; i < NB; ++i) nx[i] = *(const float4*)(np + (size_t)(4 * i + g) * (SH * HD));
+#pragma unroll
+        for (int i = 0; i < NB; ++i) { const int s = 4 * NB * kb + 4 * i + g;
+            float part = q0 * cur[i].x + q1 * cur[i].y + q2 * cur[i].z + q3 * cur[i].w; part = sum16(part);
+            if (c == 0) zl[s] = part + bias; }
+#pragma unroll
+        for (int i = 0; i < NB; ++i) cur[i] = nx[i];
+    }
+    asm volatile("s_waitcnt lgkmcnt(0)" ::: "memory");
+    __builtin_amdgcn_wave_barrier();
+    const float z0 = zl[2 * lane], z1 = zl[2 * lane + 1];
+    const float sp0 = softplus2_(z0), sp1 = softplus2_(z1);
+    float incl = sp0 + sp1;
+#pragma unroll
+    for (int off = 1; off < 64; off <<= 1) { const float t = __shfl_down(incl, off); if (lane + off < 64) incl += t; }
+    const float excl = incl - (sp0 + sp1);
+    wl[2 * lane] = exp2f(z0 - sp0 - (excl + sp1));
+    wl[2 * lane + 1] = exp2f(z1 - sp1 - excl);
+    const float Ltot = __shfl(incl, 0);
+    asm volatile("s_waitcnt lgkmcnt(0)" ::: "memory");
+    __builtin_amdgcn_wave_barrier();
+    float4 o4 = make_float4(0.f, 0.f, 0.f, 0.f);
+#pragma unroll
+    for (int vb = 0; vb < NBT; ++vb) {
+        if (vb + 1 < NBT) {
+#pragma unroll
+            for (int i = 0; i < NB; ++i) nx[i] = *(const float4*)(Vp + (size_t)(4 * NB * (vb + 1) + 4 * i + g) * (SH * HD)); }
+#pragma unroll
+        for (int i = 0; i < NB; ++i) { const float w = wl[4 * NB * vb + 4 * i + g]; o4.x += w * cur[i].x; o4.y += w * cur[i].y; o4.z += w * cur[i].z; o4.w += w * cur[i].w; }
+#pragma unroll
+        for (int i = 0; i < NB; ++i) cur[i] = nx[i];
+    }
+#pragma unroll
+    for (int off = 16; off < 64; off <<= 1) { o4.x += __shfl_xor(o4.x, off); o4.y += __shfl_xor(o4.y, off); o4.z += __shfl_xor(o4.z, off); o4.w += __shfl_xor(o4.w, off); }
+    if (g == 0) *(float4*)(dpart + (size_t)task * HD + 4 * c) = o4;
+    if (lane == 0) dl[task] = Ltot;
+    __builtin_amdgcn_wave_barrier();
+}
+#ifndef SC_THIN
+#define SC_THIN 1
+#endif
 __device__ __forceinline__ void sb_decode_wave_loop(const Params& P, float* lds) {
     unsigned* qd = (unsigned*)(P.ws + WS_BAR) + QW_DEC;
     const int lane = threadIdx.x & 63;
+    volatile LAS unsigned* scw = (volatile LAS unsigned*)((LAS unsigned char*)lds + SC_CTL_OFF_FWD);
     unsigned nxt = 0u;
     if (lane == 0) nxt = atomicAdd(qd, 2u);
     for (;;) {
         const int t = __builtin_amdgcn_readfirstlane((int)nxt);
         if (t >= DEC_NTASK) break;
         if (lane == 0) nxt = atomicAdd(qd, 2u);
-        sb_decode_task(P, lds, t); sb_decode_task(P, lds, t + 1);
+        bool thin = false;
+        bool scan_running = false;
+        if (SC_THIN && blockIdx.x < 96) { constexpr unsigned NCHU = SEQ / 16; scan_running = scw[1] < NCHU || scw[2] < NCHU || scw[3] < NCHU || scw[4] < NCHU; thin = scan_running; }
+        thin = true;
+        if (blockIdx.x < 96 && scan_running) { sb_decode_task<4>(P, lds, t); sb_decode_task<4>(P, lds, t + 1); }
+        else if (thin) { sb_decode_task<8>(P, lds, t); sb_decode_task<8>(P, lds, t + 1); }
+        else { sb_decode_task<16>(P, lds, t); sb_decode_task<16>(P, lds, t + 1); }
     }
 }
 
@@ -706,7 +751,7 @@
     float d2 = S.x * s.wr.x + S.y * s.wr.y + S.z * s.wr.z + S.w * s.wr.w;
     d1 = sum16(d1); d2 = sum16(d2);
     S.x = S.x * s.w.x - d1 * s.b.x + s.v * s.k.x; S.y = S.y * s.w.y - d1 * s.b.y + s.v * s.k.y; S.z = S.z * s.w.z - d1 * s.b.z + s.v * s.k.z; S.w = S.w * s.w.w - d1 * s.b.w + s.v * s.k.w;
-    *op = d2 - d1 * s.sc.x + s.v * s.sc.y;
+    *op = d2 + s.v * s.sc.y;
 }
 __device__ __forceinline__ float scan_step_asm(float4& S, const StepIn& s) {
     float o, d1, d2, t;
@@ -727,10 +772,8 @@
         "v_fmac_f32 %2, %28, %22\n\t" "v_fmac_f32 %3, %28, %23\n\t"
         "v_add_f32_dpp %5, %5, %5 row_ror:8 row_mask:0xf bank_mask:0xf\n\t"
         "v_add_f32_dpp %6, %6, %6 row_ror:8 row_mask:0xf bank_mask:0xf\n\t"
-        "v_mul_f32 %7, %28, %30\n\t"
+        "v_fma_f32 %4, %28, %30, %6\n\t"
         "v_fma_f32 %0, -%5, %24, %0\n\t" "v_fma_f32 %1, -%5, %25, %1\n\t" "v_fma_f32 %2, -%5, %26, %2\n\t" "v_fma_f32 %3, -%5, %27, %3\n\t"
-        "v_add_f32 %4, %6, %7\n\t"
-        "v_fma_f32 %4, -%5, %29, %4\n\t"
         "s_nop 0"
         : "+v"(S.x), "+v"(S.y), "+v"(S.z), "+v"(S.w), "=&v"(o), "=&v"(d1), "=&v"(d2), "=&v"(t)
         : "v"(s.kk.x), "v"(s.kk.y), "v"(s.kk.z), "v"(s.kk.w), "v"(s.wr.x), "v"(s.wr.y), "v"(s.wr.z), "v"(s.wr.w),
@@ -769,7 +812,7 @@
 #ifndef SC_FREE_WAVES
 #define SC_FREE_WAVES 2
 #endif
-constexpr int SC_CTL_OFF = SC_NB * 28672;
+constexpr int SC_CTL_OFF = SC_NB * 28672; static_assert(SC_CTL_OFF == SC_CTL_OFF_FWD, "scan control words");
 __device__ __forceinline__ void scan_prompt_wave(const Params& P, unsigned char* lds, int b, int h, int quarter) {
     const int tid = threadIdx.x, lane = tid & 63; const int wave = __builtin_amdgcn_readfirstlane(tid >> 6);
     constexpr int PST = RH * RSB_BLK, NCH = SEQ / SCH;
@@ -936,6 +979,76 @@
             w.y = cvtpk(o[4 * g + 2] * __uint_as_float(gt.y << 16), o[4 * g + 3] * __uint_as_float(gt.y & 0xffff0000u));
             *(uint2*)(orow + d) = w; }
 }
+struct Grp4 { volatile LAS unsigned* ctr; unsigned gen; };
+__device__ __forceinline__ void bar4(Grp4& G, int lane) {
+    asm volatile("s_waitcnt lgkmcnt(0)" ::: "memory");
+    G.gen += 4u;
+    if (lane == 0) (void)__hip_atomic_fetch_add((LAS unsigned*)G.ctr, 1u, __ATOMIC_RELAXED, __HIP_MEMORY_SCOPE_WORKGROUP);
+    unsigned spins = 0u;
+    while (*G.ctr < G.gen) { __builtin_amdgcn_s_sleep(0); if (++spins > (1u << 22)) break; }
+    asm volatile("" ::: "memory");
+}
+__device__ __forceinline__ void unit4(const Params& P, unsigned char* lds, int b, int h, int qb, int gw, Grp4& G) {
+    const int lane = threadIdx.x & 63, r32 = lane & 31, hi = lane >> 5;
+    const bf16_t* Q = (const bf16_t*)(P.ws + WS_QB); const bf16_t* K = (const bf16_t*)(P.ws + WS_KB); const bf16_t* V = (const bf16_t*)(P.ws + WS_VB);
+    const bf16_t* gate = (const bf16_t*)(P.ws + WS_GATE); bf16_t* O = (bf16_t*)(P.ws + WS_O);
+    const size_t rowbase = (size_t)b * SEQ; const int q0 = qb * 128, NT = (q0 + 128) / 64;
+    const int trel = gw * 32 + r32;
+    const size_t qrow = rowbase + q0 + trel;
+    bf16x8 qr[4];
+#pragma unroll
+    for (int d0 = 0; d0 < 4; ++d0) qr[d0] = *(const bf16x8*)(Q + qrow * SBW + h * 64 + d0 * 16 + hi * 8);
+    const bf16_t* ksrc0 = K + (rowbase + lane) * SBW + h * 64 + gw * 8;
+    const bf16_t* vsrc0 = V + (rowbase + 16 * gw + (lane >> 2)) * SBW + h * 64 + (lane & 3) * 8;
+    LAS unsigned char* l3 = (LAS unsigned char*)lds;
+#define SBA_DMA4(t, slot) do { const size_t to_ = (size_t)(t) * 64 * SBW; \
+        __builtin_amdgcn_global_load_lds((const unsigned*)(ksrc0 + to_), (LAS unsigned*)(l3 + (slot) + gw * 1024), 16, 0, 0); \
+        __builtin_amdgcn_global_load_lds((const unsigned*)(ksrc0 + to_ + 32), (LAS unsigned*)(l3 + (slot) + (gw + 4) * 1024), 16, 0, 0); \
+        __builtin_amdgcn_global_load_lds((const unsigned*)(vsrc0 + to_), (LAS unsigned*)(l3 + (slot) + 8192 + gw * 1024), 16, 0, 0); \
+        __builtin_amdgcn_global_load_lds((const unsigned*)(vsrc0 + to_ + 32), (LAS unsigned*)(l3 + (slot) + 8192 + (gw + 4) * 1024), 16, 0, 0); } while (0)
+    const int koff = hi * 1024 + r32 * 16;
+    const int voff = 8192 + ((lane >> 4) & 1) * 32 + (lane & 3) * 8 + (4 * hi + ((lane & 15) >> 2)) * 64;
+    bf16x8 ut0, ut1, uon;
+#pragma unroll
+    for (int jj = 0; jj < 8; ++jj) { const int kj = 8 * (jj >> 2) + 4 * hi + (jj & 3);
+        ut0[jj] = (kj >= r32) ? (short)0xBF80 : (short)0; ut1[jj] = (16 + kj >= r32) ? (short)0xBF80 : (short)0; uon[jj] = (short)0xBF80; }
+    f32x16 biasv; { const float b2 = P.sb_bias[h] * LOG2E;
+#pragma unroll
+        for (int r = 0; r < 16; ++r) biasv[r] = b2; }
+    f32x16 o0, o1;
+#pragma unroll
+    for (int r = 0; r < 16; ++r) { o0[r] = 0.f; o1[r] = 0.f; }
+    float R = 0.f;
+    bar4(G, lane);
+    SBA_DMA4(NT - 1, ((NT - 1) & 3) * SLOT);
+    if (NT >= 2) SBA_DMA4(NT - 2, ((NT - 2) & 3) * SLOT);
+    if (NT >= 3) SBA_DMA4(NT - 3, ((NT - 3) & 3) * SLOT);
+    if (NT >= 3) asm volatile("s_waitcnt vmcnt(8)" ::: "memory"); else if (NT >= 2) asm volatile("s_waitcnt vmcnt(4)" ::: "memory"); else asm volatile("s_waitcnt vmcnt(0)" ::: "memory");
+    bar4(G, lane);
+    for (int t = NT - 1; t >= 0; --t) {
+        const int slot = (t & 3) * SLOT;
+        if (t >= 3) SBA_DMA4(t - 3, ((t - 3) & 3) * SLOT);
+        const int jb = t - (NT - 2);
+        const lds_cptr kp0 = (lds_cptr)l3 + slot + koff, vp0 = (lds_cptr)l3 + slot + voff;
+        if (jb < 0) tile<false>(kp0, vp0, qr, biasv, ut0, ut1, uon, o0, o1, R, 0, 0, hi);
+        else if (64 * jb < gw * 32 + 31) {
+            if (64 * jb + 63 >= gw * 32) tile<true>(kp0, vp0, qr, biasv, ut0, ut1, uon, o0, o1, R, 64 * jb, trel, hi);
+            else tile<false>(kp0, vp0, qr, biasv, ut0, ut1, uon, o0, o1, R, 0, 0, hi);
+        }
+        if (t >= 3) asm volatile("s_waitcnt vmcnt(8)" ::: "memory"); else if (t == 2) asm volatile("s_waitcnt vmcnt(4)" ::: "memory"); else asm volatile("s_waitcnt vmcnt(0)" ::: "memory");
+        bar4(G, lane);
+    }
+#undef SBA_DMA4
+    const bf16_t* gr = gate + qrow * DM + 384 + h * 64; bf16_t* orow = O + qrow * DM + 384 + h * 64;
+#pragma unroll
+    for (int half = 0; half < 2; ++half)
+#pragma unroll
+        for (int g = 0; g < 4; ++g) { const int d = 32 * half + 8 * g + 4 * hi; const uint2 gt = *(const uint2*)(gr + d);
+            const f32x16& o = half ? o1 : o0;
+            uint2 w; w.x = cvtpk(o[4 * g] * __uint_as_float(gt.x << 16), o[4 * g + 1] * __uint_as_float(gt.x & 0xffff0000u));
+            w.y = cvtpk(o[4 * g + 2] * __uint_as_float(gt.y << 16), o[4 * g + 3] * __uint_as_float(gt.y & 0xffff0000u));
+            *(uint2*)(orow + d) = w; }
+}
 }
 
 __device__ __forceinline__ void p2_xattn_prompt(const Params& P, unsigned char* lds) {
@@ -1016,14 +1129,13 @@
 
 __device__ __forceinline__ void p3_scan_and_sb(const Params& P, float* lds) {
     const int tid = threadIdx.x, lane = tid & 63, wave = tid >> 6;
-    for (int task = blockIdx.x * 8 + wave; task < DB * RH * 16; task += gridDim.x * 8) {
-        const int rg = task & 15, bh = task >> 4, b = bh / RH, h = bh % RH;
-        scan_rows(P, NTOK + b, 1, h, rg * 4, P.state_wkv + (size_t)bh * HD * HD, P.out + OUT_WKV_S + (size_t)bh * HD * HD, lane);
-    }
+    unsigned* ctl = (unsigned*)(P.ws + WS_BAR);
+    __syncthreads();
     if (blockIdx.x < 96) {
         const int bh = blockIdx.x >> 2, quarter = blockIdx.x & 3, b = bh / RH, h = bh % RH;
         volatile LAS unsigned* scw = (volatile LAS unsigned*)((LAS unsigned char*)lds + SC_CTL_OFF);
         if (tid < 5) scw[tid] = 0u;
+        if (tid == 0) { XB_SPIN(xb_ld(ctl + QW_PREP_W) < (unsigned)NPREP, ctl); __builtin_amdgcn_fence(__ATOMIC_ACQUIRE, "agent"); asm volatile("s_waitcnt vmcnt(0)" ::: "memory"); }
         __syncthreads();
         scan_prompt_wave(P, (unsigned char*)lds, b, h, quarter);
         if (wave >= 5 + SC_FREE_WAVES) {
@@ -1031,22 +1143,37 @@
             while (scw[1] < NCHU || scw[2] < NCHU || scw[3] < NCHU || scw[4] < NCHU) __builtin_amdgcn_s_sleep(32);
         }
     } else {
-        volatile LAS unsigned* qw = (volatile LAS unsigned*)((LAS unsigned char*)lds + LDS_CTL + 16);
-        unsigned* qhead = (unsigned*)(P.ws + WS_BAR) + QW_SB;
-        unsigned nxt = 0u;
-        if (tid == 0) nxt = atomicAdd(qhead, 1u);
-        for (;;) {
-            if (tid == 0) qw[0] = nxt;
-            __syncthreads();
-            const unsigned u = qw[0];
-            __syncthreads();
-            if (u >= 384u) break;
-            if (tid == 0) nxt = atomicAdd(qhead, 1u);
-            const int qb = 15 - (int)(u / 24u), bh = (int)(u % 24u);
-            sba::unit(P, (unsigned char*)lds, bh / SH, bh % SH, qb);
+        const int grp = wave >> 2, gw = wave & 3;
+        volatile LAS unsigned* gctl = (volatile LAS unsigned*)((LAS unsigned char*)lds + LDS_CTL + 32);
+        if (tid < 8) gctl[tid] = 0u;
+        __syncthreads();
+        sba::Grp4 G; G.ctr = gctl + grp; G.gen = 0u;
+        if (grp == 1) sb_decode_wave_loop(P, lds);
+        {
+            volatile LAS unsigned* qw = gctl + 4 + grp;
+            unsigned* qhead = (unsigned*)(P.ws + WS_BAR) + QW_SB;
+            const bool popper = (gw == 0 && lane == 0);
+            unsigned nxt = 0u;
+            if (popper) nxt = atomicAdd(qhead, 1u);
+            for (;;) {
+                if (popper) qw[0] = nxt;
+                sba::bar4(G, lane);
+                const unsigned u = qw[0];
+                sba::bar4(G, lane);
+                if (u >= 768u) break;
+                if (popper) nxt = atomicAdd(qhead, 1u);
+                const int qb = 31 - (int)(u / 24u), bh = (int)(u % 24u);
+                sba::unit4(P, (unsigned char*)lds + grp * 4 * sba::SLOT, bh / SH, bh % SH, qb, gw, G);
+            }
         }
     }
     sb_decode_wave_loop(P, lds);
+    if (lane == 0) XB_SPIN(xb_ld(ctl + QW_PREP_W) < (unsigned)NPREP, ctl);
+    __builtin_amdgcn_fence(__ATOMIC_ACQUIRE, "agent");
+    for (int task = blockIdx.x * 8 + wave; task < DB * RH * 16; task += gridDim.x * 8) {
+        const int rg = task & 15, bh = task >> 4, b = bh / RH, h = bh % RH;
+        scan_rows(P, NTOK + b, 1, h, rg * 4, P.state_wkv + (size_t)bh * HD * HD, P.out + OUT_WKV_S + (size_t)bh * HD * HD, lane);
+    }
     __syncthreads();
 }
 
@@ -1092,7 +1219,7 @@
     for (int i = blockIdx.x * 512 + tid; i < (ROWS_P - NTK) * DM / 4; i += gridDim.x * 512) *(uint2*)(O + (size_t)NTK * DM + (size_t)i * 4) = make_uint2(0u, 0u);
 }
 
-__device__ __forceinline__ void p5_sample_out(const Params& P) {
+__device__ __forceinline__ void p5_sample_out(const Params& P, volatile unsigned* tk) {
     const int tid = threadIdx.x, row = tid >> 4, kq = tid & 15;
     const bf16_t* O = (const bf16_t*)(P.ws + WS_O) + (size_t)(NTOK + row) * DM + kq * 64;
     const bf16_t* Bt2 = (const bf16_t*)(P.ws + WS_BT2);
@@ -1110,32 +1237,24 @@
 #pragma unroll
         for (int c = 0; c < 4; ++c) acc[c] = sum16(acc[c]);
         if (kq == 0) { const size_t o = (size_t)(NTOK + row) * DM + cb * 4; const float4 xv = *(const float4*)(P.x_sample + (size_t)row * DM + cb * 4);
-            *(float4*)(yun + o) = make_float4(xv.x + acc[0], xv.y + acc[1], xv.z + acc[2], xv.w + acc[3]); }
-    }
-}
-
-__device__ __forceinline__ void p6_final_norm(const Params& P) {
-    const int tid = threadIdx.x, lane = tid & 63, wave = tid >> 6;
-    const float* yun = (const float*)(P.ws + WS_YUN);
-    const int gw = blockIdx.x * 8 + wave, nw = gridDim.x * 8;
-    for (int r0 = gw; r0 < NTK; r0 += 2 * nw) {
-        float4 x[2][4]; float ss[2] = {0.f, 0.f}; bool live[2]; float* dsts[2];
-#pragma unroll
-        for (int q = 0; q < 2; ++q) { const int r = r0 + q * nw; live[q] = r < NTK; const int rr = live[q] ? r : 0;
-            dsts[q] = rr < NTOK ? P.out + OUT_Y_P + (size_t)rr * DM : P.out + OUT_Y_S + (size_t)(rr - NTOK) * DM;
-#pragma unroll
-            for (int j = 0; j < 4; ++j) x[q][j] = *(const float4*)(yun + (size_t)rr * DM + 4 * lane + 256 * j); }
-#pragma unroll
-        for (int q = 0; q < 2; ++q) {
-#pragma unroll
-            for (int j = 0; j < 4; ++j) ss[q] += x[q][j].x * x[q][j].x + x[q][j].y * x[q][j].y + x[q][j].z * x[q][j].z + x[q][j].w * x[q][j].w;
-            ss[q] = wave_sum_fast(ss[q]); }
-#pragma unroll
-        for (int q = 0; q < 2; ++q) { if (!live[q]) continue;
-            const float rs = rsqrtf(ss[q] * (1.f / DM) + NORM_EPS);
-#pragma unroll
-            for (int j = 0; j < 4; ++j) { const float4 gg = *(const float4*)(P.final_norm_g + 4 * lane + 256 * j);
-                *(float4*)(dsts[q] + 4 * lane + 256 * j) = make_float4(x[q][j].x * rs * gg.x, x[q][j].y * rs * gg.y, x[q][j].z * rs * gg.z, x[q][j].w * rs * gg.w); } }
+            const float yv[4] = {xv.x + acc[0], xv.y + acc[1], xv.z + acc[2], xv.w + acc[3]};
+#pragma unroll
+            for (int c = 0; c < 4; ++c) __hip_atomic_store((unsigned*)(yun + o + c), __float_as_uint(yv[c]), __ATOMIC_RELAXED, __HIP_MEMORY_SCOPE_AGENT); }
+    }
+    unsigned* ctl = (unsigned*)(P.ws + WS_BAR);
+    asm volatile("s_waitcnt vmcnt(0)" ::: "memory");
+    __syncthreads();
+    if (tid == 0) tk[0] = xb_add(ctl + QW_SAMP, 1u);
+    __syncthreads();
+    const int lane = tid & 63, wave = tid >> 6;
+    if (tk[0] == gridDim.x - 1u) for (int r = wave; r < DB; r += 8) {
+        float v[16]; float ss = 0.f;
+#pragma unroll
+        for (int j = 0; j < 16; ++j) { v[j] = __uint_as_float(__hip_atomic_load((unsigned*)(yun + (size_t)(NTOK + r) * DM + lane + 64 * j), __ATOMIC_RELAXED, __HIP_MEMORY_SCOPE_AGENT)); ss += v[j] * v[j]; }
+        ss = wave_sum_fast(ss);
+        const float rs = rsqrtf(ss * (1.f / DM) + NORM_EPS);
+#pragma unroll
+        for (int j = 0; j < 16; ++j) P.out[OUT_Y_S + (size_t)r * DM + lane + 64 * j] = v[j] * rs * P.final_norm_g[lane + 64 * j];
     }
 }
 
@@ -1163,11 +1282,15 @@
     }
     SEAM(1);
     if (IN(2)) {
-        for (int rep = 0; rep < NREP(20); ++rep) p2_rwkv_prep(P, ldsf);
-        for (int rep = 0; rep < NREP(21); ++rep) p2_xattn_prompt(P, lds);
-        for (int rep = 0; rep < NREP(22); ++rep) p2_xattn_sample(P, ldsf);
-    }
-    SEAM(2);
+        if (blockIdx.x < NPREP) {
+            p2_rwkv_prep(P, ldsf);
+            asm volatile("s_waitcnt vmcnt(0)" ::: "memory");
+            __syncthreads();
+            if (threadIdx.x == 0) { __builtin_amdgcn_fence(__ATOMIC_RELEASE, "agent"); asm volatile("s_waitcnt vmcnt(0)" ::: "memory"); (void)xb_add((unsigned*)(P.ws + WS_BAR) + QW_PREP_W, 1u); }
+        }
+        p2_xattn_prompt(P, lds);
+        p2_xattn_sample(P, ldsf);
+    }
     if (IN(3)) { p3_scan_and_sb(P, ldsf); }
     SEAM(3);
     if (IN(4)) { for (int rep = 0; rep < NREP(4); ++rep) p4_combine(P, ldsf); }
@@ -1175,12 +1298,10 @@
     if (IN(5)) {
         pg8::Gemm g{(const bf16_t*)(P.ws + WS_O), (const bf16_t*)(P.ws + WS_BT2), NTOK, DM, DM};
         pg8::GridOrder S; S.init(64, 4, 0, 0, 0, 1, (int)gridDim.x, (int)((blockIdx.x % 8) * (gridDim.x / 8) + blockIdx.x / 8));
-        EpiG2 E{P.x_prompt, P.x_sample, (float*)(P.ws + WS_YUN)};
-        for (int rep = 0; rep < NREP(5); ++rep) pg8::gemm_phase<EpiG2, pg8::GridOrder>((PG8_LAS unsigned char*)lds, g, S, E);
-        p5_sample_out(P);
-    }
-    SEAM(5);
-    if (IN(6)) { for (int rep = 0; rep < NREP(6); ++rep) p6_final_norm(P); }
+        EpiG2N E{P.x_prompt, P.out + OUT_Y_P, P.final_norm_g, (unsigned*)(P.ws + WS_YUN), (unsigned*)(P.ws + WS_BAR), (float*)(lds + LDS_STAGE)};
+        p5_sample_out(P, (volatile unsigned*)(lds + LDS_STAGE + 8192));
+        pg8::gemm_phase<EpiG2N, pg8::GridOrder>((PG8_LAS unsigned char*)lds, g, S, E);
+    }
 #undef IN
 #undef SEAM
 }
```

Result: faster. 807.5 us (-5.8%).
